# Optimization experiments

Hardware: AMD Instinct MI355X
Metric: run time of the kernel (lower is better)

The kernel has to match this reference:

```python
"""One inference step of a 2-layer hybrid streaming encoder trunk, run for two request groups that share one set of weights.

Layer pattern: even layers = forgetting attention (FoX, 8 heads) || multi-scale causal pooling mixer (4 channel groups) as parallel head groups behind one combined input projection and one output projection; odd layers = stick-breaking attention (16 heads). Every layer is followed by a squared-ReLU MLP. Each sub-layer: RMSNorm -> adaLN shift/scale from c -> sub-layer -> gated residual add. One final RMSNorm.

Inputs:
  x_prompt (BATCH, SEQ, D_MODEL)          first SEQ frames of BATCH new streams (positions 0..SEQ-1)
  x_sample (DEC_BATCH, DEC_SEQ, D_MODEL)  next frames of DEC_BATCH running streams (positions PAST_LEN..)
  c_prompt (BATCH, D_MODEL), c_sample (DEC_BATCH, D_MODEL)  per-sequence conditioning vectors
  cache_fox_k, cache_fox_v (N_AB, DEC_BATCH, PAST_LEN, H_A, DH)   FoX K/V rows
  cache_fox_logf (N_AB, DEC_BATCH, PAST_LEN, H_A)                 FoX per-row log forget values
  state_pool (N_AB, DEC_BATCH, POOL_HIST, B_WIDTH)                last 15 pooling-input rows
  cache_sb_k, cache_sb_v (N_C, DEC_BATCH, PAST_LEN, H_C, DH)      stick-breaking K/V rows
  followed by the weights.
Returns the tuple
  (y_prompt (BATCH, SEQ, D_MODEL), y_sample (DEC_BATCH, DEC_SEQ, D_MODEL),
   fox_k_p, fox_v_p (N_AB, BATCH, SEQ, H_A, DH), fox_logf_p (N_AB, BATCH, SEQ, H_A),
   pool_p (N_AB, BATCH, POOL_HIST, B_WIDTH), sb_k_p, sb_v_p (N_C, BATCH, SEQ, H_C, DH),
   fox_k_s, fox_v_s (N_AB, DEC_BATCH, DEC_SEQ, H_A, DH), fox_logf_s (N_AB, DEC_BATCH, DEC_SEQ, H_A),
   pool_s (N_AB, DEC_BATCH, POOL_HIST, B_WIDTH), sb_k_s, sb_v_s (N_C, DEC_BATCH, DEC_SEQ, H_C, DH)).
"""
import jax, jax.numpy as jnp
from jax import lax

D_MODEL = 1024
BATCH = 2
SEQ = 8192
DEPTH = 2
DEC_BATCH = 16
DEC_SEQ = 16
PAST_LEN = 4096

Q_BLOCK = 128
DH = 64
H_A = 8
A_WIDTH = H_A * DH
B_WIDTH = D_MODEL - A_WIDTH
POOL_WINDOWS = (2, 4, 8, 16)
N_POOL_GROUPS = len(POOL_WINDOWS)
POOL_GC = B_WIDTH // N_POOL_GROUPS
POOL_HIST = max(POOL_WINDOWS) - 1
H_C = D_MODEL // DH
D_FF = 4 * D_MODEL
N_AB = (DEPTH + 1) // 2
N_C = DEPTH // 2
AB_IN = 3 * A_WIDTH + H_A + B_WIDTH
EPS = 1e-6


def _rmsnorm(x, g):
    xf = x.astype(jnp.float32)
    y = xf * lax.rsqrt(jnp.mean(xf * xf, axis=-1, keepdims=True) + EPS)
    return (y * g.astype(jnp.float32)).astype(x.dtype)


def _sq_relu_mlp(h, w_up, w_down):
    return jnp.square(jax.nn.relu(h @ w_up)) @ w_down


def _fox_attend(q, fq, q_pos, k, v, fk, k_pos):
    s = jnp.einsum("bqhd,bkhd->bhqk", q, k).astype(jnp.float32) * (DH ** -0.5)
    s = s + jnp.swapaxes(fq, 1, 2)[..., :, None] - jnp.swapaxes(fk, 1, 2)[..., None, :]
    mask = k_pos[None, :] <= q_pos[:, None]
    p = jax.nn.softmax(jnp.where(mask, s, -jnp.inf), axis=-1)
    return jnp.einsum("bhqk,bkhd->bqhd", p.astype(v.dtype), v)


def _sb_attend(q, q_pos, k, v, k_pos):
    z = jnp.einsum("bqhd,bkhd->bhqk", q, k).astype(jnp.float32) * (DH ** -0.5)
    valid = k_pos[None, :] < q_pos[:, None]
    log1m = jnp.where(valid, jax.nn.log_sigmoid(-z), 0.0)
    later = lax.cumsum(log1m, axis=3, reverse=True) - log1m
    a = jnp.where(valid, jnp.exp(jax.nn.log_sigmoid(z) + later), 0.0)
    return jnp.einsum("bhqk,bkhd->bqhd", a.astype(v.dtype), v)


def _query_blocks(attend, q_side, q_pos, kv_side):
    b, l = q_side[0].shape[:2]
    nb = l // Q_BLOCK
    qs = tuple(jnp.moveaxis(a.reshape((b, nb, Q_BLOCK) + a.shape[2:]), 1, 0) for a in q_side)
    ps = q_pos.reshape(nb, Q_BLOCK)
    out = lax.map(lambda blk: attend(*blk[0], blk[1], *kv_side), (qs, ps))
    return jnp.moveaxis(out, 0, 1).reshape((b, l) + out.shape[3:])


def _multiscale_pool(u, u_hist, p0):
    b, l, _ = u.shape
    u_ext = jnp.concatenate([u_hist.astype(u.dtype), u], axis=1)
    csum = jnp.cumsum(u_ext.astype(jnp.float32), axis=1)
    csum = jnp.concatenate([jnp.zeros((b, 1, B_WIDTH), jnp.float32), csum], axis=1)
    end = csum[:, POOL_HIST + 1:POOL_HIST + 1 + l]
    pos = p0 + jnp.arange(l)
    means = []
    for g, w in enumerate(POOL_WINDOWS):
        sl = slice(g * POOL_GC, (g + 1) * POOL_GC)
        start = csum[:, POOL_HIST + 1 - w:POOL_HIST + 1 - w + l, sl]
        cnt = jnp.minimum(pos + 1, w).astype(jnp.float32)[None, :, None]
        means.append((end[..., sl] - start) / cnt)
    pooled = jnp.concatenate(means, axis=-1) - u.astype(jnp.float32)
    return pooled.astype(u.dtype), u_ext[:, -POOL_HIST:]


def _ab_mixer(h, w_in, b_f, w_pool, pool_scale, w_out, past):
    b, l, _ = h.shape
    proj = h @ w_in
    q, k, v, f_logit, u = jnp.split(proj, [A_WIDTH, 2 * A_WIDTH, 3 * A_WIDTH, 3 * A_WIDTH + H_A], axis=-1)
    q = q.reshape(b, l, H_A, DH)
    k = k.reshape(b, l, H_A, DH)
    v = v.reshape(b, l, H_A, DH)
    logf = jax.nn.log_sigmoid((f_logit + b_f).astype(jnp.float32))
    if past is None:
        p0 = 0
        fcum = jnp.cumsum(logf, axis=1)
        pos = jnp.arange(l)
        a_out = _query_blocks(_fox_attend, (q, fcum), pos, (k, v, fcum, pos))
        u_hist = jnp.zeros((b, POOL_HIST, B_WIDTH), u.dtype)
    else:
        pk, pv, plogf, u_hist = past
        p0 = pk.shape[1]
        k_all = jnp.concatenate([pk.astype(k.dtype), k], axis=1)
        v_all = jnp.concatenate([pv.astype(v.dtype), v], axis=1)
        fcum = jnp.cumsum(jnp.concatenate([plogf.astype(jnp.float32), logf], axis=1), axis=1)
        k_pos = jnp.arange(p0 + l)
        q_pos = p0 + jnp.arange(l)
        a_out = _fox_attend(q, fcum[:, p0:], q_pos, k_all, v_all, fcum, k_pos)
    pooled, new_rows = _multiscale_pool(u, u_hist, p0)
    pooled = jnp.einsum("blgc,gce->blge", pooled.reshape(b, l, N_POOL_GROUPS, POOL_GC), w_pool)
    pooled = pooled.reshape(b, l, B_WIDTH) * pool_scale
    y = jnp.concatenate([a_out.reshape(b, l, A_WIDTH), pooled], axis=-1) @ w_out
    return y, (k, v, logf, new_rows)


def _sb_mixer(h, w_in, w_out, past):
    b, l, _ = h.shape
    q, k, v = jnp.split(h @ w_in, 3, axis=-1)
    q = q.reshape(b, l, H_C, DH)
    k = k.reshape(b, l, H_C, DH)
    v = v.reshape(b, l, H_C, DH)
    if past is None:
        pos = jnp.arange(l)
        out = _query_blocks(_sb_attend, (q,), pos, (k, v, pos))
    else:
        pk, pv = past
        p0 = pk.shape[1]
        k_all = jnp.concatenate([pk.astype(k.dtype), k], axis=1)
        v_all = jnp.concatenate([pv.astype(v.dtype), v], axis=1)
        out = _sb_attend(q, p0 + jnp.arange(l), k_all, v_all, jnp.arange(p0 + l))
    return out.reshape(b, l, D_MODEL) @ w_out, (k, v)


def _trunk(x, c, past, w_ada, b_ada, norm_g, w_in_ab, b_forget, w_pool, pool_scale,
           w_out_ab, w_in_sb, w_out_sb, w_up, w_down, final_g):
    fk_l, fv_l, fl_l, pool_l, sk_l, sv_l = [], [], [], [], [], []
    cond = jax.nn.silu(c)
    for i in range(DEPTH):
        j = i // 2
        mod = cond @ w_ada[i] + b_ada[i]
        sh1, sc1, g1, sh2, sc2, g2 = (m[:, None, :] for m in jnp.split(mod, 6, axis=-1))
        h = _rmsnorm(x, norm_g[i, 0]) * (1 + sc1) + sh1
        if i % 2 == 0:
            lp = None if past is None else (past[0][j], past[1][j], past[2][j], past[3][j])
            y, (k, v, lf, rows) = _ab_mixer(h, w_in_ab[j], b_forget[j], w_pool[j], pool_scale[j], w_out_ab[j], lp)
            fk_l.append(k)
            fv_l.append(v)
            fl_l.append(lf)
            pool_l.append(rows)
        else:
            lp = None if past is None else (past[4][j], past[5][j])
            y, (k, v) = _sb_mixer(h, w_in_sb[j], w_out_sb[j], lp)
            sk_l.append(k)
            sv_l.append(v)
        x = x + g1 * y
        h = _rmsnorm(x, norm_g[i, 1]) * (1 + sc2) + sh2
        x = x + g2 * _sq_relu_mlp(h, w_up[i], w_down[i])
    states = (jnp.stack(fk_l), jnp.stack(fv_l), jnp.stack(fl_l), jnp.stack(pool_l), jnp.stack(sk_l), jnp.stack(sv_l))
    return _rmsnorm(x, final_g), states


def setup_inputs(seed: int = 0) -> dict:
    key = jax.random.key(seed)
    ks = jax.random.split(key, 24)

    def nrm(k, shape, scale):
        return jax.random.normal(k, shape, jnp.float32) * scale

    return {
        "x_prompt": nrm(ks[0], (BATCH, SEQ, D_MODEL), 1.0),
        "x_sample": nrm(ks[1], (DEC_BATCH, DEC_SEQ, D_MODEL), 1.0),
        "c_prompt": nrm(ks[2], (BATCH, D_MODEL), 1.0),
        "c_sample": nrm(ks[3], (DEC_BATCH, D_MODEL), 1.0),
        "cache_fox_k": nrm(ks[4], (N_AB, DEC_BATCH, PAST_LEN, H_A, DH), 1.0),
        "cache_fox_v": nrm(ks[5], (N_AB, DEC_BATCH, PAST_LEN, H_A, DH), 1.0),
        "cache_fox_logf": jax.nn.log_sigmoid(2.0 + nrm(ks[6], (N_AB, DEC_BATCH, PAST_LEN, H_A), 1.0)),
        "state_pool": nrm(ks[7], (N_AB, DEC_BATCH, POOL_HIST, B_WIDTH), 1.0),
        "cache_sb_k": nrm(ks[8], (N_C, DEC_BATCH, PAST_LEN, H_C, DH), 1.0),
        "cache_sb_v": nrm(ks[9], (N_C, DEC_BATCH, PAST_LEN, H_C, DH), 1.0),
        "w_ada": nrm(ks[10], (DEPTH, D_MODEL, 6 * D_MODEL), 0.5 * D_MODEL ** -0.5),
        "b_ada": nrm(ks[11], (DEPTH, 6 * D_MODEL), 0.02),
        "norm_g": 1.0 + nrm(ks[12], (DEPTH, 2, D_MODEL), 0.1),
        "w_in_ab": nrm(ks[13], (N_AB, D_MODEL, AB_IN), D_MODEL ** -0.5),
        "b_forget": 2.0 + nrm(ks[14], (N_AB, H_A), 0.5),
        "w_pool": nrm(ks[15], (N_AB, N_POOL_GROUPS, POOL_GC, POOL_GC), POOL_GC ** -0.5),
        "pool_scale": 1.0 + nrm(ks[16], (N_AB, B_WIDTH), 0.1),
        "w_out_ab": nrm(ks[17], (N_AB, D_MODEL, D_MODEL), D_MODEL ** -0.5),
        "w_in_sb": nrm(ks[18], (N_C, D_MODEL, 3 * D_MODEL), D_MODEL ** -0.5),
        "w_out_sb": nrm(ks[19], (N_C, D_MODEL, D_MODEL), D_MODEL ** -0.5),
        "w_up": nrm(ks[20], (DEPTH, D_MODEL, D_FF), D_MODEL ** -0.5),
        "w_down": nrm(ks[21], (DEPTH, D_FF, D_MODEL), D_FF ** -0.5),
        "final_g": 1.0 + nrm(ks[22], (D_MODEL,), 0.1),
    }


def reference(x_prompt, x_sample, c_prompt, c_sample, cache_fox_k, cache_fox_v, cache_fox_logf,
              state_pool, cache_sb_k, cache_sb_v, w_ada, b_ada, norm_g, w_in_ab, b_forget, w_pool,
              pool_scale, w_out_ab, w_in_sb, w_out_sb, w_up, w_down, final_g):
    y_prompt, (fk_p, fv_p, fl_p, pool_p, sk_p, sv_p) = _trunk(
        x_prompt, c_prompt, None, w_ada, b_ada, norm_g, w_in_ab, b_forget, w_pool, pool_scale,
        w_out_ab, w_in_sb, w_out_sb, w_up, w_down, final_g)
    past = (cache_fox_k, cache_fox_v, cache_fox_logf, state_pool, cache_sb_k, cache_sb_v)
    y_sample, (fk_s, fv_s, fl_s, pool_s, sk_s, sv_s) = _trunk(
        x_sample, c_sample, past, w_ada, b_ada, norm_g, w_in_ab, b_forget, w_pool, pool_scale,
        w_out_ab, w_in_sb, w_out_sb, w_up, w_down, final_g)
    return (y_prompt, y_sample, fk_p, fv_p, fl_p, pool_p, sk_p, sv_p, fk_s, fv_s, fl_s, pool_s, sk_s, sv_s)
```

## Files before the change

kernel.hip:

```cpp
#include <hip/hip_runtime.h>
#include <hip/hip_cooperative_groups.h>
#include <cstdio>
#include <cstdint>
namespace cg = cooperative_groups;
__device__ __forceinline__ int tid_l() { int t = threadIdx.x; asm volatile("" : "+v"(t)); return t; }
namespace pg8 {
#define PG8_LAS __attribute__((address_space(3)))
typedef unsigned short bf16_t;
typedef short bf16x8 __attribute__((ext_vector_type(8)));
typedef float f32x4 __attribute__((ext_vector_type(4)));
typedef unsigned u32x4 __attribute__((ext_vector_type(4)));
constexpr int BM = 256, BK = 64, HALF = 128, HTB = HALF * BK * 2  , STAGE_BYTES = 8 * HTB, NXCD = 8, WGM = 8;

__host__ __device__ __forceinline__ int lds_byte(int r, int c) { const int st = (r >> 4) * 2 + (c >> 5), rr = r & 15, cc = c & 31, ob = rr * 64 + cc * 2; return st * 1024 + (ob ^ (((ob >> 9) & 1) << 5)); }
__host__ __device__ __forceinline__ void stage_rc(int b, int& R, int& C) { const int st = b / 1024, sb = b % 1024, swz = sb ^ (((sb >> 9) & 1) << 5); R = (st >> 1) * 16 + swz / 64; C = (st & 1) * 32 + (swz % 64) / 2; }
__host__ __device__ __forceinline__ int perm32(int rho) { const int n = rho >> 4, i = rho & 15; return 8 * (i >> 2) + 4 * n + (i & 3); }

struct Unit { int pm, pn; };
struct Gemm { const bf16_t* A; const bf16_t* Bt; int M, N, K; };

struct StaticOrder {
    int nM, nN, nwg, G, c;
    __host__ __device__ void init(int M, int N, int G_, int c_) { nM = M / BM; nN = N / BM; nwg = nM * nN; G = G_; c = c_; }
    __host__ __device__ bool next(int i, Unit& u) const {
        const long L = (long)i * G + c; if (L >= nwg) return false;
        int wgid = (int)L; { const int q = nwg / NXCD, r = nwg % NXCD, xcd = wgid % NXCD, off = wgid / NXCD; wgid = (xcd < r ? xcd * (q + 1) : r * (q + 1) + (xcd - r) * q) + off; }
        const int nig = WGM * nN, gid = wgid / nig, fm = gid * WGM, gsz = (nM - fm) < WGM ? (nM - fm) : WGM;
        u.pm = fm + ((wgid % nig) % gsz); u.pn = (wgid % nig) / gsz; return true;
    }
    __device__ __forceinline__ void a_ready(const Unit&) const {}
    __device__ __forceinline__ void done(const Unit&) const {}
};

__device__ __forceinline__ unsigned cvt_pk_bf16(float lo, float hi) { unsigned r; asm volatile("v_cvt_pk_bf16_f32 %0, %1, %2" : "=v"(r) : "v"(lo), "v"(hi)); return r; }
template <class Epi, class Sched, bool ALIGN_EPI = false, bool SP2 = false>
__device__ __forceinline__ void gemm_phase(PG8_LAS unsigned char* lds, const Gemm g, const Sched& S, const Epi& E) {
    const int tid = tid_l(), wid = __builtin_amdgcn_readfirstlane(tid >> 6), lane = tid & 63, wr = wid >> 2, wc = wid & 3, fr = lane & 15, fq = lane >> 4;
    const int K = g.K, nt = K / BK;
    unsigned voffA[2], voffB[2];
#pragma unroll
    for (int i = 0; i < 2; ++i) { int R, C; stage_rc(tid * 16 + i * 8192, R, C); const int Rb = Epi::PERM ? ((R & ~31) + perm32(R & 31)) : R;
        voffA[i] = (unsigned)(R * K + C) * 2u; voffB[i] = (unsigned)(Rb * K + C) * 2u; }
    const size_t kstep = (size_t)(BK * 2);
    const size_t hstep = (size_t)HALF * K * 2;
    const size_t tstep = 2 * hstep;
    const unsigned ldsw = (unsigned)wid * 1024u;
    const int aoff = lds_byte(wr * 64 + fr, fq * 8), boff = lds_byte(wc * 32 + fr, fq * 8);
#define PG8_SA(b, h) (((b) * 2 + (h)) * HTB)
#define PG8_SB(b, h) ((4 + (b) * 2 + (h)) * HTB)
#define PG8_STAGE(bufoff, gbase, voff) do { _Pragma("unroll") for (int _i = 0; _i < 2; ++_i) \
        __builtin_amdgcn_global_load_lds((const unsigned*)((const char*)(gbase) + (voff)[_i]), (PG8_LAS unsigned*)(lds + (bufoff) + ldsw + _i * 8192), 16, 0, 0); } while (0)
#define PG8_LDA(dst, b, h) do { _Pragma("unroll") for (int m = 0; m < 4; ++m) _Pragma("unroll") for (int k = 0; k < 2; ++k) dst[m][k] = *(const PG8_LAS bf16x8*)(lds + PG8_SA(b, h) + aoff + m * 2048 + k * 1024); } while (0)
#define PG8_LDB(dst, b, h) do { _Pragma("unroll") for (int n = 0; n < 2; ++n) _Pragma("unroll") for (int k = 0; k < 2; ++k) dst[n][k] = *(const PG8_LAS bf16x8*)(lds + PG8_SB(b, h) + boff + n * 2048 + k * 1024); } while (0)
#define PG8_MMA(ai, bj, At, Bt) do { __builtin_amdgcn_s_setprio(1); _Pragma("unroll") for (int m = 0; m < 4; ++m) _Pragma("unroll") for (int n = 0; n < 2; ++n) _Pragma("unroll") for (int k = 0; k < 2; ++k) \
        acc[ai][bj][m][n] = __builtin_amdgcn_mfma_f32_16x16x32_bf16(Bt[n][k], At[m][k], acc[ai][bj][m][n], 0, 0, 0); __builtin_amdgcn_s_setprio(0); } while (0)
#define PG8_WAIT_V(n) asm volatile("s_waitcnt vmcnt(" #n ")" ::: "memory")
#define PG8_WAIT_L(n) asm volatile("s_waitcnt lgkmcnt(" #n ")" ::: "memory")
#define PG8_BAR __builtin_amdgcn_s_barrier()
#define PG8_SCHED __builtin_amdgcn_sched_barrier(0)
    Unit cur, nxt; int ui = 0;
    if (!S.next(0, cur)) return;
    f32x4 acc[2][2][4][2];
#pragma unroll
    for (int a = 0; a < 2; ++a)
#pragma unroll
        for (int b = 0; b < 2; ++b)
#pragma unroll
            for (int m = 0; m < 4; ++m)
#pragma unroll
                for (int n = 0; n < 2; ++n) acc[a][b][m][n] = (f32x4){0.f, 0.f, 0.f, 0.f};
    bf16x8 At[4][2], B0[2][2], B1[2][2];
    const char* cA = (const char*)g.A + (size_t)cur.pm * tstep; const char* cB = (const char*)g.Bt + (size_t)cur.pn * tstep;
    S.a_ready(cur);
    if constexpr (SP2) {
        PG8_STAGE(PG8_SB(0, 0), cB, voffB); PG8_STAGE(PG8_SB(0, 1), cB + hstep, voffB); PG8_STAGE(PG8_SA(0, 0), cA, voffA); PG8_STAGE(PG8_SA(0, 1), cA + hstep, voffA);
        if (wr == 1) PG8_BAR;
        PG8_WAIT_V(2); PG8_BAR;
        PG8_STAGE(PG8_SB(1, 0), cB + kstep, voffB); PG8_STAGE(PG8_SA(1, 0), cA + kstep, voffA); PG8_STAGE(PG8_SB(1, 1), cB + hstep + kstep, voffB);
        PG8_WAIT_V(6); PG8_BAR;
    } else {
        PG8_STAGE(PG8_SB(0, 0), cB, voffB); PG8_STAGE(PG8_SA(0, 0), cA, voffA); PG8_STAGE(PG8_SB(0, 1), cB + hstep, voffB); PG8_STAGE(PG8_SA(0, 1), cA + hstep, voffA);
        if (wr == 1) PG8_BAR;
        PG8_WAIT_V(4); PG8_BAR;
        PG8_STAGE(PG8_SB(1, 0), cB + kstep, voffB); PG8_STAGE(PG8_SA(1, 0), cA + kstep, voffA); PG8_STAGE(PG8_SB(1, 1), cB + hstep + kstep, voffB);
        PG8_WAIT_V(6); PG8_BAR;
    }
    for (;;) {
        const bool has_next = S.next(ui + 1, nxt);
        const char* nA = has_next ? (const char*)g.A + (size_t)nxt.pm * tstep : cA; const char* nB = has_next ? (const char*)g.Bt + (size_t)nxt.pn * tstep : cB;
        for (int t = 0; t < nt; t += 2) {
            const bool last = (t == nt - 2);
            const char* a1 = cA + (size_t)(t + 1) * kstep;
            const char* a2 = last ? nA : cA + (size_t)(t + 2) * kstep; const char* b2 = last ? nB : cB + (size_t)(t + 2) * kstep;
            const char* a3 = a2 + kstep; const char* b3 = b2 + kstep;
            if (last && has_next) S.a_ready(nxt);
            if constexpr (SP2) {
            PG8_LDB(B0, 0, 0); PG8_LDB(B1, 0, 1); PG8_SCHED; PG8_LDA(At, 0, 0); PG8_STAGE(PG8_SA(1, 1), a1 + hstep, voffA);
            PG8_WAIT_V(8); PG8_WAIT_L(0); PG8_BAR; PG8_MMA(0, 0, At, B0); PG8_MMA(0, 1, At, B1); PG8_BAR; PG8_SCHED;
            PG8_LDA(At, 0, 1); PG8_STAGE(PG8_SB(0, 0), b2, voffB); PG8_STAGE(PG8_SB(0, 1), b2 + hstep, voffB); PG8_STAGE(PG8_SA(0, 0), a2, voffA);
            PG8_WAIT_V(8); PG8_WAIT_L(0); PG8_BAR; PG8_MMA(1, 0, At, B0); PG8_MMA(1, 1, At, B1); PG8_BAR; PG8_SCHED;
            PG8_LDB(B0, 1, 0); PG8_LDB(B1, 1, 1); PG8_SCHED; PG8_LDA(At, 1, 0); PG8_STAGE(PG8_SA(0, 1), a2 + hstep, voffA);
            PG8_WAIT_V(8); PG8_WAIT_L(0); PG8_BAR; PG8_MMA(0, 0, At, B0); PG8_MMA(0, 1, At, B1); PG8_BAR; PG8_SCHED;
            PG8_LDA(At, 1, 1); PG8_STAGE(PG8_SB(1, 0), b3, voffB); PG8_STAGE(PG8_SB(1, 1), b3 + hstep, voffB); PG8_STAGE(PG8_SA(1, 0), a3, voffA);
            PG8_WAIT_V(8); PG8_WAIT_L(0); PG8_BAR; PG8_MMA(1, 0, At, B0); PG8_MMA(1, 1, At, B1); PG8_BAR; PG8_SCHED;
            } else {
            PG8_LDB(B0, 0, 0); PG8_SCHED; PG8_LDA(At, 0, 0); PG8_STAGE(PG8_SA(1, 1), a1 + hstep, voffA);
            PG8_WAIT_L(8); PG8_BAR; PG8_WAIT_L(0); PG8_MMA(0, 0, At, B0); PG8_BAR; PG8_SCHED;
            PG8_LDB(B1, 0, 1); PG8_STAGE(PG8_SB(0, 0), b2, voffB);
            PG8_BAR; PG8_WAIT_L(0); PG8_MMA(0, 1, At, B1); PG8_BAR;
            PG8_LDA(At, 0, 1); PG8_STAGE(PG8_SA(0, 0), a2, voffA);
            PG8_BAR; PG8_WAIT_L(0); PG8_MMA(1, 0, At, B0); PG8_BAR; PG8_SCHED;
            PG8_STAGE(PG8_SB(0, 1), b2 + hstep, voffB);
            PG8_WAIT_V(6); PG8_BAR; PG8_MMA(1, 1, At, B1); PG8_BAR;
            PG8_LDB(B0, 1, 0); PG8_SCHED; PG8_LDA(At, 1, 0); PG8_STAGE(PG8_SA(0, 1), a2 + hstep, voffA);
            PG8_WAIT_L(8); PG8_BAR; PG8_WAIT_L(0); PG8_MMA(0, 0, At, B0); PG8_BAR; PG8_SCHED;
            PG8_LDB(B1, 1, 1); PG8_STAGE(PG8_SB(1, 0), b3, voffB);
            PG8_BAR; PG8_WAIT_L(0); PG8_MMA(0, 1, At, B1); PG8_BAR;
            PG8_LDA(At, 1, 1); PG8_STAGE(PG8_SA(1, 0), a3, voffA);
            PG8_BAR; PG8_WAIT_L(0); PG8_MMA(1, 0, At, B0); PG8_BAR; PG8_SCHED;
            PG8_STAGE(PG8_SB(1, 1), b3 + hstep, voffB);
            PG8_WAIT_V(6); PG8_BAR; PG8_MMA(1, 1, At, B1); PG8_BAR;
            }
        }
        if constexpr (ALIGN_EPI) { if (wr == 0) PG8_BAR; }
        if constexpr (!Epi::AFTER_DRAIN) { E(acc, cur, wr, wc, fr, fq); S.done(cur); }
        if (!has_next) break;
#pragma unroll
        for (int a = 0; a < 2; ++a)
#pragma unroll
            for (int b = 0; b < 2; ++b)
#pragma unroll
                for (int m = 0; m < 4; ++m)
#pragma unroll
                    for (int n = 0; n < 2; ++n) acc[a][b][m][n] = (f32x4){0.f, 0.f, 0.f, 0.f};
        cur = nxt; cA = nA; cB = nB; ++ui;
        if constexpr (ALIGN_EPI) { if (wr == 1) PG8_BAR; }
    }
    PG8_WAIT_V(0);
    if constexpr (!ALIGN_EPI) { if (wr == 0) PG8_BAR; }
    PG8_BAR;
    if constexpr (Epi::AFTER_DRAIN) { E.fused(acc, cur, wr, wc, fr, fq, lds, wid, lane); S.done(cur); }
#undef PG8_SA
#undef PG8_SB
#undef PG8_STAGE
#undef PG8_LDA
#undef PG8_LDB
#undef PG8_MMA
#undef PG8_WAIT_V
#undef PG8_WAIT_L
#undef PG8_BAR
#undef PG8_SCHED
}
}

#define LAS __attribute__((address_space(3)))
typedef unsigned short bf16_t;
typedef short bf16x8 __attribute__((ext_vector_type(8)));
typedef short s16x4 __attribute__((ext_vector_type(4)));
typedef float f32x4 __attribute__((ext_vector_type(4)));
typedef float f32x16 __attribute__((ext_vector_type(16)));
typedef unsigned u32x4 __attribute__((ext_vector_type(4)));
typedef unsigned u32x2 __attribute__((ext_vector_type(2)));
typedef float f32x2_t __attribute__((ext_vector_type(2)));
typedef __bf16 bf16x2_t __attribute__((ext_vector_type(2)));

constexpr int TP = 16384, TS = 256, TT = TP + TS, DM = 1024, DFF = 4096;
constexpr int SEQ = 8192, PAST = 4096, LPAD = 4160, NSEQ = 18;
constexpr float LOG2E = 1.4426950408889634f;
constexpr int NTHR = 512, NWV = 8;
constexpr int LDS_RING = 131072, LDS_BYTES = LDS_RING + 1024;

struct Params {
    const float *x_prompt, *x_sample, *c_prompt, *c_sample, *cfk, *cfv, *cfl, *spool, *csk, *csv;
    const float *w_ada, *b_ada, *norm_g, *w_in_ab, *b_forget, *w_pool, *pool_scale, *w_out_ab, *w_in_sb, *w_out_sb, *w_up, *w_down, *final_g;
    float *y_p, *y_s, *fk_p, *fv_p, *fl_p, *pool_p, *sk_p, *sv_p, *fk_s, *fv_s, *fl_s, *pool_s, *sk_s, *sv_s;
    unsigned* ctl; float *mod, *Wf, *Fp, *Fs;
    bf16_t *Wab, *Woab, *Wsb, *Wosb, *Wup, *Wdn, *XN;
    float* X; bf16_t *Q, *Kp, *Vp; float* U; bf16_t *CAT, *H;
};

#define DI __device__ __forceinline__
DI unsigned cvtpk(float lo, float hi) { f32x2_t v = {lo, hi}; bf16x2_t b = __builtin_convertvector(v, bf16x2_t); return __builtin_bit_cast(unsigned, b); }
DI int seq_of(int t) { return t < TP ? (t >> 13) : 2 + ((t - TP) >> 4); }
DI float wave_sum(float v) {
#pragma unroll
    for (int o = 1; o < 64; o <<= 1) v += __shfl_xor(v, o);
    return v;
}
DI void st_bf4(bf16_t* p, f32x4 v) { u32x2 w; w.x = cvtpk(v[0], v[1]); w.y = cvtpk(v[2], v[3]); *(u32x2*)p = w; }
#define LDS_WAIT() asm volatile("s_waitcnt lgkmcnt(0)" ::: "memory")

DI void tr_item(const float* W, int ldw, int k0, int c0, bf16_t* WT, int ldt, int r0, int kd0, LAS float* scr, int lane) {
#pragma unroll 8
    for (int i = 0; i < 32; ++i) { const int kk = 2 * i + (lane >> 5); scr[kk * 33 + (lane & 31)] = W[(size_t)(k0 + kk) * ldw + c0 + (lane & 31)]; }
    LDS_WAIT();
    const int c = lane & 7;
#pragma unroll
    for (int j = 0; j < 4; ++j) { const int n = (lane >> 3) + 8 * j; const LAS float* s = scr + (8 * c) * 33 + n;
        u32x4 o; o.x = cvtpk(s[0 * 33], s[1 * 33]); o.y = cvtpk(s[2 * 33], s[3 * 33]); o.z = cvtpk(s[4 * 33], s[5 * 33]); o.w = cvtpk(s[6 * 33], s[7 * 33]);
        *(u32x4*)(WT + (size_t)(r0 + n) * ldt + kd0 + 8 * c) = o; }
    LDS_WAIT();
}

DI void phase0(const Params& p, LAS unsigned char* lds) {
    const int tid = tid_l(), lane = tid & 63, wave = tid >> 6;
    if ((int)blockIdx.x < 192) {
        LAS float* cond = (LAS float*)lds;
        LAS float* red = (LAS float*)(lds + 73728);
        for (int i = tid; i < NSEQ * 1024; i += NTHR) { const int s = i >> 10, k = i & 1023; const float c = s < 2 ? p.c_prompt[s * 1024 + k] : p.c_sample[(s - 2) * 1024 + k]; cond[i] = c / (1.0f + expf(-c)); }
        __syncthreads();
        for (int item = blockIdx.x; item < 192; item += gridDim.x) {
            const int layer = item / 96, col0 = (item % 96) * 64, quad = tid & 15, kc = tid >> 4;
            float acc[NSEQ][4];
#pragma unroll
            for (int s = 0; s < NSEQ; ++s) { acc[s][0] = 0.f; acc[s][1] = 0.f; acc[s][2] = 0.f; acc[s][3] = 0.f; }
            const float* wp = p.w_ada + ((size_t)layer * 1024 + kc * 32) * 6144 + col0 + 4 * quad;
#pragma unroll 4
            for (int kk = 0; kk < 32; ++kk) { const f32x4 w = *(const f32x4*)(wp + (size_t)kk * 6144);
#pragma unroll
                for (int s = 0; s < NSEQ; ++s) { const float cs = cond[s * 1024 + kc * 32 + kk]; acc[s][0] += cs * w[0]; acc[s][1] += cs * w[1]; acc[s][2] += cs * w[2]; acc[s][3] += cs * w[3]; } }
#pragma unroll
            for (int s = 0; s < NSEQ; ++s)
#pragma unroll
                for (int j = 0; j < 4; ++j) { float v = acc[s][j]; v += __shfl_xor(v, 16); v += __shfl_xor(v, 32); if (lane < 16) red[((wave * 16 + quad) * NSEQ + s) * 4 + j] = v; }
            __syncthreads();
            for (int o = tid; o < 16 * NSEQ * 4; o += NTHR) { const int qd = o / (NSEQ * 4), rem = o % (NSEQ * 4), s = rem >> 2, j = rem & 3; float sum = 0.f;
#pragma unroll
                for (int w = 0; w < 8; ++w) sum += red[((w * 16 + qd) * NSEQ + s) * 4 + j];
                const int col = col0 + 4 * qd + j; p.mod[((size_t)layer * NSEQ + s) * 6144 + col] = sum + p.b_ada[layer * 6144 + col]; }
            __syncthreads();
        }
    }
    for (int it = (int)gridDim.x - 1 - (int)blockIdx.x; it < 128; it += gridDim.x) {
        const int g = it >> 5, rem = it & 31, cblk = rem >> 1, n = (rem & 1) * 512 + tid;
        LAS float* wps = (LAS float*)lds;
        __syncthreads();
        for (int i = tid; i < 1024; i += NTHR) { const int j = i >> 7, e = i & 127; wps[i] = p.w_pool[((g * 128) + cblk * 8 + j) * 128 + e] * p.pool_scale[128 * g + e]; }
        __syncthreads();
        float acc[8];
#pragma unroll
        for (int j = 0; j < 8; ++j) acc[j] = 0.f;
        const float* wo = p.w_out_ab + (size_t)(512 + 128 * g) * 1024 + n;
#pragma unroll 8
        for (int e = 0; e < 128; ++e) { const float wv = wo[(size_t)e * 1024];
#pragma unroll
            for (int j = 0; j < 8; ++j) acc[j] += wps[j * 128 + e] * wv; }
        u32x4 o; o.x = cvtpk(acc[0], acc[1]); o.y = cvtpk(acc[2], acc[3]); o.z = cvtpk(acc[4], acc[5]); o.w = cvtpk(acc[6], acc[7]);
        *(u32x4*)(p.Woab + (size_t)n * 1024 + 512 + 128 * g + cblk * 8) = o;
    }
    for (int i = blockIdx.x * NTHR + tid; i < 8192; i += gridDim.x * NTHR) { const int h = i >> 10, k = i & 1023; p.Wf[i] = p.w_in_ab[(size_t)k * 2056 + 1536 + h]; }
    __syncthreads();
    LAS float* scr = (LAS float*)(lds + wave * 16384);
    const int gw = blockIdx.x * NWV + wave, NGW = gridDim.x * NWV;
    constexpr int NITEMS = 1024 + 256 + 1536 + 512 + 4096 + 4096;
    for (int it = gw; it < NITEMS; it += NGW) {
        int r = it;
        if (r < 1024) { const int kb = r >> 6, n0 = (r & 63) * 32, c0 = n0 < 1536 ? n0 : n0 + 8; tr_item(p.w_in_ab, 2056, kb * 64, c0, p.Wab, 1024, n0, kb * 64, scr, lane); continue; } r -= 1024;
        if (r < 256) { const int kb = r >> 5, n0 = (r & 31) * 32; tr_item(p.w_out_ab, 1024, kb * 64, n0, p.Woab, 1024, n0, kb * 64, scr, lane); continue; } r -= 256;
        if (r < 1536) { const int kb = r / 96, n0 = (r % 96) * 32; tr_item(p.w_in_sb, 3072, kb * 64, n0, p.Wsb, 1024, n0, kb * 64, scr, lane); continue; } r -= 1536;
        if (r < 512) { const int kb = r >> 5, n0 = (r & 31) * 32; tr_item(p.w_out_sb, 1024, kb * 64, n0, p.Wosb, 1024, n0, kb * 64, scr, lane); continue; } r -= 512;
        if (r < 4096) { const int layer = r >> 11, r2 = r & 2047, kb = r2 >> 7, n0 = (r2 & 127) * 32;
            tr_item(p.w_up + (size_t)layer * 1024 * 4096, 4096, kb * 64, n0, p.Wup + (size_t)layer * 4096 * 1024, 1024, n0, kb * 64, scr, lane); continue; } r -= 4096;
        { const int layer = r >> 11, r2 = r & 2047, kb = r2 >> 5, n0 = (r2 & 31) * 32;
            tr_item(p.w_down + (size_t)layer * 4096 * 1024, 1024, kb * 64, n0, p.Wdn + (size_t)layer * 1024 * 4096, 4096, n0, kb * 64, scr, lane); }
    }
}

template <bool FLOGIT>
DI void norm_phase(const Params& p, int layer, int which, const float* xin_p, const float* xin_s) {
    const int tid = tid_l(), lane = tid & 63, wave = tid >> 6;
    const int gw = blockIdx.x * NWV + wave, NGW = gridDim.x * NWV;
    const float* gptr = p.norm_g + (layer * 2 + which) * 1024;
    for (int t = gw; t < TT; t += NGW) {
        const float* xr = t < TP ? xin_p + (size_t)t * 1024 : xin_s + (size_t)(t - TP) * 1024;
        const float* md = p.mod + ((size_t)layer * NSEQ + seq_of(t)) * 6144 + (which ? 3072 : 0);
        f32x4 v[4]; float ss = 0.f;
#pragma unroll
        for (int j = 0; j < 4; ++j) { v[j] = *(const f32x4*)(xr + 4 * lane + 256 * j); ss += (v[j][0] * v[j][0] + v[j][1] * v[j][1]) + (v[j][2] * v[j][2] + v[j][3] * v[j][3]); }
        const float rstd = 1.0f / sqrtf(wave_sum(ss) * (1.0f / 1024.0f) + 1e-6f);
        float fd[8];
#pragma unroll
        for (int h = 0; h < 8; ++h) fd[h] = 0.f;
#pragma unroll
        for (int j = 0; j < 4; ++j) { const int col = 4 * lane + 256 * j;
            const f32x4 g = *(const f32x4*)(gptr + col), sh = *(const f32x4*)(md + col), sc = *(const f32x4*)(md + 1024 + col);
            f32x4 y;
#pragma unroll
            for (int e = 0; e < 4; ++e) y[e] = (v[j][e] * rstd * g[e]) * (1.0f + sc[e]) + sh[e];
            st_bf4(p.XN + (size_t)t * 1024 + col, y);
            if (FLOGIT) {
#pragma unroll
                for (int h = 0; h < 8; ++h) { const f32x4 w = *(const f32x4*)(p.Wf + h * 1024 + col); fd[h] += (y[0] * w[0] + y[1] * w[1]) + (y[2] * w[2] + y[3] * w[3]); } }
        }
        if (FLOGIT) {
            float mine = 0.f;
#pragma unroll
            for (int h = 0; h < 8; ++h) { const float s = wave_sum(fd[h]); if (lane == h) mine = s; }
            if (lane < 8) { const float z = mine + p.b_forget[lane]; const float lf = fminf(z, 0.f) - log1pf(expf(-fabsf(z)));
                if (t < TP) p.fl_p[(size_t)t * 8 + lane] = lf; else p.fl_s[(size_t)(t - TP) * 8 + lane] = lf; }
        }
    }
}
DI void final_norm_phase(const Params& p) {
    const int tid = tid_l(), lane = tid & 63, wave = tid >> 6;
    const int gw = blockIdx.x * NWV + wave, NGW = gridDim.x * NWV;
    for (int t = gw; t < TT; t += NGW) {
        const float* xr = p.X + (size_t)t * 1024; float* yr = t < TP ? p.y_p + (size_t)t * 1024 : p.y_s + (size_t)(t - TP) * 1024;
        f32x4 v[4]; float ss = 0.f;
#pragma unroll
        for (int j = 0; j < 4; ++j) { v[j] = *(const f32x4*)(xr + 4 * lane + 256 * j); ss += (v[j][0] * v[j][0] + v[j][1] * v[j][1]) + (v[j][2] * v[j][2] + v[j][3] * v[j][3]); }
        const float rstd = 1.0f / sqrtf(wave_sum(ss) * (1.0f / 1024.0f) + 1e-6f);
#pragma unroll
        for (int j = 0; j < 4; ++j) { const int col = 4 * lane + 256 * j; const f32x4 g = *(const f32x4*)(p.final_g + col); f32x4 y;
#pragma unroll
            for (int e = 0; e < 4; ++e) y[e] = v[j][e] * rstd * g[e];
            *(f32x4*)(yr + col) = y; }
    }
}

struct EmitQkvAB { bf16_t *Q, *Kp, *Vp; float *U, *fk_p, *fv_p, *fk_s, *fv_s;
    DI void emit(int t, int c, f32x4 v) const {
        if (c < 512) { st_bf4(Q + (size_t)t * 512 + c, v * (0.125f * LOG2E)); }
        else if (c < 1024) { const int cc = c - 512; if (t < TP) { st_bf4(Kp + (size_t)t * 512 + cc, v); *(f32x4*)(fk_p + (size_t)t * 512 + cc) = v; } else *(f32x4*)(fk_s + (size_t)(t - TP) * 512 + cc) = v; }
        else if (c < 1536) { const int cc = c - 1024; if (t < TP) { st_bf4(Vp + (size_t)t * 512 + cc, v); *(f32x4*)(fv_p + (size_t)t * 512 + cc) = v; } else *(f32x4*)(fv_s + (size_t)(t - TP) * 512 + cc) = v; }
        else { *(f32x4*)(U + (size_t)t * 512 + (c - 1536)) = v; }
    } };
struct EmitQkvSB { bf16_t *Q, *Kp, *Vp; float *sk_p, *sv_p, *sk_s, *sv_s;
    DI void emit(int t, int c, f32x4 v) const {
        if (c < 1024) { st_bf4(Q + (size_t)t * 1024 + c, v * (0.125f * LOG2E)); }
        else if (c < 2048) { const int cc = c - 1024; if (t < TP) { st_bf4(Kp + (size_t)t * 1024 + cc, v); *(f32x4*)(sk_p + (size_t)t * 1024 + cc) = v; } else *(f32x4*)(sk_s + (size_t)(t - TP) * 1024 + cc) = v; }
        else { const int cc = c - 2048; if (t < TP) { st_bf4(Vp + (size_t)t * 1024 + cc, v); *(f32x4*)(sv_p + (size_t)t * 1024 + cc) = v; } else *(f32x4*)(sv_s + (size_t)(t - TP) * 1024 + cc) = v; }
    } };
struct EmitRes { const float* xin_p; const float* xin_s; const float* modg; float* X;
    DI void emit(int t, int c, f32x4 v) const {
        const float* xr = t < TP ? xin_p + (size_t)t * 1024 : xin_s + (size_t)(t - TP) * 1024;
        const f32x4 x = *(const f32x4*)(xr + c), g = *(const f32x4*)(modg + (size_t)seq_of(t) * 6144 + c);
        *(f32x4*)(X + (size_t)t * 1024 + c) = x + g * v;
    } };
struct EmitUp { bf16_t* H;
    DI void emit(int t, int c, f32x4 v) const { f32x4 r;
#pragma unroll
        for (int e = 0; e < 4; ++e) { const float a = fmaxf(v[e], 0.f); r[e] = a * a; }
        st_bf4(H + (size_t)t * 4096 + c, r); } };

template <class F> struct EpiEmit {
    static constexpr bool PERM = false, AFTER_DRAIN = false;
    F f;
    DI void operator()(const pg8::f32x4 (&acc)[2][2][4][2], const pg8::Unit& u, int wr, int wc, int fr, int fq) const {
        const int row0 = u.pm * 256 + wr * 64 + fr, col0 = u.pn * 256 + wc * 32 + 4 * fq;
#pragma unroll
        for (int ai = 0; ai < 2; ++ai)
#pragma unroll
            for (int m = 0; m < 4; ++m)
#pragma unroll
                for (int bj = 0; bj < 2; ++bj)
#pragma unroll
                    for (int n = 0; n < 2; ++n) f.emit(row0 + ai * 128 + m * 16, col0 + bj * 128 + n * 16, acc[ai][bj][m][n]);
    }
};

template <class F, int KS>
DI void skinny_gemm(LAS unsigned char* lds, const bf16_t* A, const bf16_t* Bt, int N, int K, const F& f) {
    const int tid = tid_l(), lane = tid & 63, wave = tid >> 6, fr = lane & 15, fq = lane >> 4;
    constexpr int WPB = 8 / KS;
    const int wsub = wave % WPB, kh = wave / WPB, Kh = K / KS;
    LAS f32x4* red = (LAS f32x4*)lds;
    for (int item0 = blockIdx.x * WPB; item0 < N; item0 += gridDim.x * WPB) {
        const int item = item0 + wsub, rb = item & 15, cb = item >> 4;
        const bf16_t* ap = A + (size_t)(rb * 16 + fr) * K + kh * Kh + 8 * fq;
        const bf16_t* bp = Bt + (size_t)(cb * 16 + fr) * K + kh * Kh + 8 * fq;
        f32x4 acc = {0.f, 0.f, 0.f, 0.f};
        for (int ks = 0; ks < Kh; ks += 512) {
            bf16x8 a[16], b[16];
#pragma unroll
            for (int i = 0; i < 16; ++i) { a[i] = *(const bf16x8*)(ap + ks + 32 * i); b[i] = *(const bf16x8*)(bp + ks + 32 * i); }
#pragma unroll
            for (int i = 0; i < 16; ++i) acc = __builtin_amdgcn_mfma_f32_16x16x32_bf16(b[i], a[i], acc, 0, 0, 0);
        }
        if (KS == 2) { if (kh == 1) red[wsub * 64 + lane] = acc; __syncthreads(); if (kh == 0) acc = acc + red[wsub * 64 + lane]; }
        if (kh == 0) f.emit(TP + rb * 16 + fr, cb * 16 + 4 * fq, acc);
        if (KS == 2) __syncthreads();
    }
}

template <class F>
DI void gemm_all(LAS unsigned char* lds, const bf16_t* A, const bf16_t* Bt, int N, int K, const F& f) {
    { pg8::Gemm g{A, Bt, TP, N, K}; pg8::StaticOrder S; S.init(TP, N, (int)gridDim.x, (int)blockIdx.x);
      EpiEmit<F> E{f};
      pg8::gemm_phase<EpiEmit<F>, pg8::StaticOrder, true, true>(lds, g, S, E); }
    __syncthreads();
    if (K > 1024) skinny_gemm<F, 2>(lds, A + (size_t)TP * K, Bt, N, K, f); else skinny_gemm<F, 1>(lds, A + (size_t)TP * K, Bt, N, K, f);
}

template <int PER>
DI void scan_item(LAS unsigned char* lds, const float* src_a, int na, const float* src_b, int ntot, int stride, float* dst, int ndst) {
    const int tid = tid_l(), lane = tid & 63, wave = tid >> 6;
    LAS float* wt = (LAS float*)lds;
    float v[PER]; float tot = 0.f;
#pragma unroll
    for (int i = 0; i < PER; ++i) { const int pos = tid * PER + i; float x = 0.f; if (pos < na) x = src_a[(size_t)pos * stride]; else if (pos < ntot) x = src_b[(size_t)(pos - na) * stride]; tot += x; v[i] = tot; }
    float inc = tot;
#pragma unroll
    for (int o = 1; o < 64; o <<= 1) { const float t = __shfl_up(inc, o); if (lane >= o) inc += t; }
    __syncthreads();
    if (lane == 63) wt[wave] = inc;
    __syncthreads();
    float base = 0.f;
#pragma unroll
    for (int w = 0; w < 8; ++w) if (w < wave) base += wt[w];
    const float ex = base + inc - tot;
#pragma unroll
    for (int i = 0; i < PER; ++i) { const int pos = tid * PER + i; if (pos < ntot) dst[pos] = ex + v[i]; else if (pos < ndst) dst[pos] = 0.f; }
}
DI void phase3(const Params& p, LAS unsigned char* lds) {
    const int tid = tid_l();
    for (int it = blockIdx.x; it < 144; it += gridDim.x) {
        if (it < 16) { scan_item<16>(lds, p.fl_p + (size_t)(it >> 3) * SEQ * 8 + (it & 7), SEQ, nullptr, SEQ, 8, p.Fp + (size_t)it * SEQ, SEQ); }
        else { const int bh = it - 16, b = bh >> 3, h = bh & 7;
            scan_item<9>(lds, p.cfl + (size_t)b * PAST * 8 + h, PAST, p.fl_s + (size_t)b * 16 * 8 + h, PAST + 16, 8, p.Fs + (size_t)bh * LPAD, LPAD); }
    }
    for (int i = blockIdx.x * NTHR + tid; i < TT * 128; i += gridDim.x * NTHR) {
        const int t = i >> 7, c = (i & 127) * 4, g = c >> 7, w = 2 << g;
        const f32x4 u = *(const f32x4*)(p.U + (size_t)t * 512 + c);
        f32x4 sum = u; float cnt;
        if (t < TP) { const int pos = t & (SEQ - 1); const int nw = pos + 1 < w ? pos + 1 : w; cnt = (float)nw;
            for (int k = 1; k < nw; ++k) sum += *(const f32x4*)(p.U + (size_t)(t - k) * 512 + c);
            if (pos >= SEQ - 15) *(f32x4*)(p.pool_p + ((size_t)(t >> 13) * 15 + (pos - (SEQ - 15))) * 512 + c) = u;
        } else { const int b = (t - TP) >> 4, loc = (t - TP) & 15; cnt = (float)w;
            for (int k = 1; k < w; ++k) { const int li = loc - k; sum += li >= 0 ? *(const f32x4*)(p.U + (size_t)(t - k) * 512 + c) : *(const f32x4*)(p.spool + ((size_t)b * 15 + 15 + li) * 512 + c); }
            if (loc >= 1) *(f32x4*)(p.pool_s + ((size_t)b * 15 + loc - 1) * 512 + c) = u;
        }
        f32x4 r;
#pragma unroll
        for (int e = 0; e < 4; ++e) r[e] = sum[e] / cnt - u[e];
        st_bf4(p.CAT + (size_t)t * 1024 + 512 + c, r);
    }
}

constexpr int AKS = 9216;
constexpr int ABUF = 2 * AKS + 256;
#define MFMA32(a, b, c) __builtin_amdgcn_mfma_f32_32x32x16_bf16((a), (b), (c), 0, 0, 0)
DI float max3f(float a, float b, float c) { float r; asm("v_max3_f32 %0, %1, %2, %3" : "=v"(r) : "v"(a), "v"(b), "v"(c)); return r; }
DI bf16x8 pack8(const f32x16& s, int base) { u32x4 w; w.x = cvtpk(s[base], s[base + 1]); w.y = cvtpk(s[base + 2], s[base + 3]); w.z = cvtpk(s[base + 4], s[base + 5]); w.w = cvtpk(s[base + 6], s[base + 7]); return __builtin_bit_cast(bf16x8, w); }
#define TR4(O) "ds_read_b64_tr_b16 %" #O ", %16 offset:"
#define TR16(v, addr) asm volatile( \
    "ds_read_b64_tr_b16 %0, %16\n\tds_read_b64_tr_b16 %1, %16 offset:64\n\tds_read_b64_tr_b16 %2, %16 offset:576\n\tds_read_b64_tr_b16 %3, %16 offset:640\n\t" \
    "ds_read_b64_tr_b16 %4, %16 offset:1152\n\tds_read_b64_tr_b16 %5, %16 offset:1216\n\tds_read_b64_tr_b16 %6, %16 offset:1728\n\tds_read_b64_tr_b16 %7, %16 offset:1792\n\t" \
    "ds_read_b64_tr_b16 %8, %16 offset:2304\n\tds_read_b64_tr_b16 %9, %16 offset:2368\n\tds_read_b64_tr_b16 %10, %16 offset:2880\n\tds_read_b64_tr_b16 %11, %16 offset:2944\n\t" \
    "ds_read_b64_tr_b16 %12, %16 offset:3456\n\tds_read_b64_tr_b16 %13, %16 offset:3520\n\tds_read_b64_tr_b16 %14, %16 offset:4032\n\tds_read_b64_tr_b16 %15, %16 offset:4096" \
    : "=&v"(v[0]), "=&v"(v[1]), "=&v"(v[2]), "=&v"(v[3]), "=&v"(v[4]), "=&v"(v[5]), "=&v"(v[6]), "=&v"(v[7]), "=&v"(v[8]), "=&v"(v[9]), "=&v"(v[10]), "=&v"(v[11]), "=&v"(v[12]), "=&v"(v[13]), "=&v"(v[14]), "=&v"(v[15]) \
    : "v"(addr) : "memory")
#define TRWAIT(v) asm volatile("s_waitcnt lgkmcnt(0)" : "+v"(v[0]), "+v"(v[1]), "+v"(v[2]), "+v"(v[3]), "+v"(v[4]), "+v"(v[5]), "+v"(v[6]), "+v"(v[7]), "+v"(v[8]), "+v"(v[9]), "+v"(v[10]), "+v"(v[11]), "+v"(v[12]), "+v"(v[13]), "+v"(v[14]), "+v"(v[15]) :: "memory")

template <int MODE>
DI void s_tile(LAS unsigned char* lds, unsigned kaddr, unsigned faddr, const bf16x8 (&qf)[4], f32x16& s0, f32x16& s1) {
    if (MODE == 0) {
#pragma unroll
        for (int g = 0; g < 4; ++g) { const f32x4 f0 = *(const LAS f32x4*)(lds + faddr + 16 * g), f1 = *(const LAS f32x4*)(lds + faddr + 64 + 16 * g);
#pragma unroll
            for (int r = 0; r < 4; ++r) { s0[4 * g + r] = f0[r]; s1[4 * g + r] = f1[r]; } }
    } else {
#pragma unroll
        for (int i = 0; i < 16; ++i) { s0[i] = 0.f; s1[i] = 0.f; }
    }
#pragma unroll
    for (int s = 0; s < 4; ++s) { const bf16x8 k0 = *(const LAS bf16x8*)(lds + kaddr + s * 32), k1 = *(const LAS bf16x8*)(lds + kaddr + 16 * 144 + s * 32);
        s0 = MFMA32(k0, qf[s], s0); s1 = MFMA32(k1, qf[s], s1); }
}
DI float fox_max(f32x16& s0, f32x16& s1, bool domask, int kpos0, int qpos) {
    if (domask) {
#pragma unroll
        for (int i = 0; i < 16; ++i) { if (kpos0 + i > qpos) s0[i] = -INFINITY; if (kpos0 + 16 + i > qpos) s1[i] = -INFINITY; }
    }
    float tmax = fmaxf(s0[0], s1[0]);
#pragma unroll
    for (int i = 1; i < 16; ++i) tmax = max3f(tmax, s0[i], s1[i]);
    return fmaxf(tmax, __shfl_xor(tmax, 32));
}
DI void fox_rest(f32x16& s0, f32x16& s1, f32x16& o0, f32x16& o1, float& m_run, float& l_run, float tmax) {
    const float m_new = fmaxf(m_run, tmax);
    if (__builtin_amdgcn_ballot_w64(m_new - m_run > 8.0f) != 0ull) {
        const float alpha = __builtin_amdgcn_exp2f(m_run - m_new);
        m_run = m_new; l_run *= alpha;
#pragma unroll
        for (int i = 0; i < 16; ++i) { o0[i] *= alpha; o1[i] *= alpha; }
    }
    float ls = 0.f;
#pragma unroll
    for (int i = 0; i < 16; ++i) { const float p0 = __builtin_amdgcn_exp2f(s0[i] - m_run), p1 = __builtin_amdgcn_exp2f(s1[i] - m_run); s0[i] = p0; s1[i] = p1; ls += p0 + p1; }
    l_run += ls;
}
DI void sb_weights(f32x16& s0, f32x16& s1, float& R, bool domask, int kpos0, int qpos, int hh) {
#pragma unroll
    for (int i = 0; i < 16; ++i) { s0[i] = __builtin_amdgcn_rcpf(1.0f + __builtin_amdgcn_exp2f(s0[i])); s1[i] = __builtin_amdgcn_rcpf(1.0f + __builtin_amdgcn_exp2f(s1[i])); }
    if (domask) {
#pragma unroll
        for (int i = 0; i < 16; ++i) { if (kpos0 + i >= qpos) s0[i] = 1.0f; if (kpos0 + 16 + i >= qpos) s1[i] = 1.0f; }
    }
    float c = 1.0f;
#pragma unroll
    for (int i = 15; i >= 0; --i) { const float cn = c * s1[i]; s1[i] = c - cn; c = cn; }
#pragma unroll
    for (int i = 15; i >= 0; --i) { const float cn = c * s0[i]; s0[i] = c - cn; c = cn; }
    const float cp = __shfl_xor(c, 32);
    const float scale = hh == 0 ? R * cp : R;
#pragma unroll
    for (int i = 0; i < 16; ++i) { s0[i] *= scale; s1[i] *= scale; }
    R = R * (c * cp);
}
DI void pv_tile(const s16x4 (&v)[16], const f32x16& s0, const f32x16& s1, f32x16& o0, f32x16& o1) {
    bf16x8 pf;
    pf = pack8(s0, 0); o0 = MFMA32(__builtin_shufflevector(v[0], v[2], 0, 1, 2, 3, 4, 5, 6, 7), pf, o0); o1 = MFMA32(__builtin_shufflevector(v[1], v[3], 0, 1, 2, 3, 4, 5, 6, 7), pf, o1);
    pf = pack8(s0, 8); o0 = MFMA32(__builtin_shufflevector(v[4], v[6], 0, 1, 2, 3, 4, 5, 6, 7), pf, o0); o1 = MFMA32(__builtin_shufflevector(v[5], v[7], 0, 1, 2, 3, 4, 5, 6, 7), pf, o1);
    pf = pack8(s1, 0); o0 = MFMA32(__builtin_shufflevector(v[8], v[10], 0, 1, 2, 3, 4, 5, 6, 7), pf, o0); o1 = MFMA32(__builtin_shufflevector(v[9], v[11], 0, 1, 2, 3, 4, 5, 6, 7), pf, o1);
    pf = pack8(s1, 8); o0 = MFMA32(__builtin_shufflevector(v[12], v[14], 0, 1, 2, 3, 4, 5, 6, 7), pf, o0); o1 = MFMA32(__builtin_shufflevector(v[13], v[15], 0, 1, 2, 3, 4, 5, 6, 7), pf, o1);
}
DI void attn_store(bf16_t* op, const f32x16& o0, const f32x16& o1) {
#pragma unroll
    for (int g = 0; g < 4; ++g) { u32x2 w0, w1; w0.x = cvtpk(o0[4 * g], o0[4 * g + 1]); w0.y = cvtpk(o0[4 * g + 2], o0[4 * g + 3]); w1.x = cvtpk(o1[4 * g], o1[4 * g + 1]); w1.y = cvtpk(o1[4 * g + 2], o1[4 * g + 3]);
        *(u32x2*)(op + 8 * g) = w0; *(u32x2*)(op + 32 + 8 * g) = w1; }
}

template <int MODE>
DI void tile_compute(unsigned va, f32x16& c0, f32x16& c1, f32x16& o0, f32x16& o1, float& m_run, float& l_run, float& R, bool domask, int kpos0, int qpos, int hh) {
    if (MODE == 0) {
        const float tmax = fox_max(c0, c1, domask, kpos0, qpos);
        if (__builtin_amdgcn_ballot_w64(tmax - m_run > -126.0f) == 0ull) return;
        s16x4 v[16];
        TR16(v, va);
        fox_rest(c0, c1, o0, o1, m_run, l_run, tmax);
        TRWAIT(v);
        pv_tile(v, c0, c1, o0, o1);
    } else {
        if (__builtin_amdgcn_ballot_w64(R != 0.f) == 0ull) return;
        s16x4 v[16];
        TR16(v, va);
        sb_weights(c0, c1, R, domask, kpos0, qpos, hh);
        TRWAIT(v);
        pv_tile(v, c0, c1, o0, o1);
    }
}
DI void sb_post(LAS unsigned char* lds, int t, int wave, int lane, float R) { if (lane == 0) *(LAS unsigned*)(lds + LDS_RING + 64 + (t & 1) * 32 + wave * 4) = (__builtin_amdgcn_ballot_w64(R != 0.f) != 0ull) ? 1u : 0u; }
DI bool sb_all_done(LAS unsigned char* lds, int t) { const LAS u32x4* fp = (const LAS u32x4*)(lds + LDS_RING + 64 + (t & 1) * 32); const u32x4 a = fp[0], b = fp[1];
    return __builtin_amdgcn_readfirstlane((a.x | a.y | a.z | a.w) | (b.x | b.y | b.z | b.w)) == 0u; }

template <int MODE, bool DIAG>
DI void prompt_iter(LAS unsigned char* lds, unsigned ldsb, int t, int jt_w, int qpos, int hh, const bf16x8 (&qf)[4], unsigned kofs, unsigned fofs, unsigned vofs,
                    f32x16& c0, f32x16& c1, f32x16& n0, f32x16& n1, f32x16& o0, f32x16& o1, float& m_run, float& l_run, float& R) {
    if (t >= 1 && (!DIAG || t - 1 <= jt_w)) { const unsigned bo = ((t - 1) % 3) * ABUF; s_tile<MODE>(lds, bo + kofs, bo + fofs, qf, n0, n1); }
    if (!DIAG || t <= jt_w) tile_compute<MODE>(ldsb + (t % 3) * ABUF + vofs, c0, c1, o0, o1, m_run, l_run, R, DIAG && (t == jt_w), 64 * t + 32 * hh, qpos, hh);
}
template <int MODE, int H>
DI void attn_prompt(const Params& p, LAS unsigned char* lds, int b, int head, int qb) {
    constexpr int PITCH = H * 64;
    const int tid = tid_l(), lane = tid & 63, wave = tid >> 6, l31 = lane & 31, hh = lane >> 5;
    const int row = tid >> 3, ch = tid & 7;
    const int top = 4 * qb + 3, jt_w = 4 * qb + (wave >> 1), qpos = 256 * qb + 32 * wave + l31, qrow = b * SEQ + qpos;
    bf16x8 qf[4];
    { const bf16_t* qp = p.Q + (size_t)qrow * PITCH + head * 64 + 8 * hh;
#pragma unroll
      for (int s = 0; s < 4; ++s) qf[s] = *(const bf16x8*)(qp + 16 * s); }
    const float* Fh = p.Fp + (size_t)(b * 8 + (MODE == 0 ? head : 0)) * SEQ;
    float fref = 0.f; if (MODE == 0) fref = Fh[256 * qb];
    f32x16 o0, o1;
#pragma unroll
    for (int i = 0; i < 16; ++i) { o0[i] = 0.f; o1[i] = 0.f; }
    float m_run = -INFINITY, l_run = 0.f, R = 1.0f;
    u32x4 kA, vA, kB, vB; float fA = 0.f, fB = 0.f;
    const bf16_t* kg = p.Kp + (size_t)(b * SEQ + row) * PITCH + head * 64 + ch * 8;
    const bf16_t* vg = p.Vp + (size_t)(b * SEQ + row) * PITCH + head * 64 + ch * 8;
#define PL_LOAD(JT, KR, VR, FR) do { const int jt_ = (JT); KR = *(const u32x4*)(kg + (size_t)jt_ * 64 * PITCH); VR = *(const u32x4*)(vg + (size_t)jt_ * 64 * PITCH); \
        if (MODE == 0 && tid < 64) FR = (fref - Fh[64 * jt_ + tid]) * LOG2E; } while (0)
#define PL_STORE(JT, KR, VR, FR) do { const unsigned bo_ = (unsigned)(((JT) % 3) * ABUF); *(LAS u32x4*)(lds + bo_ + row * 144 + ch * 16) = KR; *(LAS u32x4*)(lds + bo_ + AKS + row * 144 + ch * 16) = VR; \
        if (MODE == 0 && tid < 64) *(LAS float*)(lds + bo_ + 2 * AKS + tid * 4) = FR; } while (0)
#define PL_STAGE(T, KR, VR, FR) do { if ((T) >= 2) PL_STORE((T) - 2, KR, VR, FR); if ((T) >= 4) PL_LOAD((T) - 4, KR, VR, FR); } while (0)
    const unsigned ldsb = (unsigned)(uintptr_t)lds;
    const unsigned krow = 32 * ((l31 >> 2) & 1) + 4 * (l31 >> 3) + (l31 & 3);
    const unsigned kofs = krow * 144 + hh * 16, fofs = 2 * AKS + hh * 128;
    const unsigned vofs = AKS + (32 * hh + ((lane & 15) >> 2)) * 144 + 32 * ((lane >> 4) & 1) + 8 * (lane & 3);
    __syncthreads();
    PL_LOAD(top, kA, vA, fA); PL_LOAD(top - 1, kB, vB, fB);
    PL_STORE(top, kA, vA, fA); PL_STORE(top - 1, kB, vB, fB);
    PL_LOAD(top - 2, kA, vA, fA); PL_LOAD(top - 3, kB, vB, fB);
    __syncthreads();
    f32x16 sa0, sa1, sb0, sb1;
#pragma unroll
    for (int i = 0; i < 16; ++i) { sa0[i] = 0.f; sa1[i] = 0.f; sb0[i] = 0.f; sb1[i] = 0.f; }
    if (top <= jt_w) s_tile<MODE>(lds, (top % 3) * ABUF + kofs, (top % 3) * ABUF + fofs, qf, sa0, sa1);
    bool done = false;
#define PL_ITER(T, DG, KR, VR, FR, C0, C1, N0, N1) do { PL_STAGE(T, KR, VR, FR); \
        prompt_iter<MODE, DG>(lds, ldsb, (T), jt_w, qpos, hh, qf, kofs, fofs, vofs, C0, C1, N0, N1, o0, o1, m_run, l_run, R); \
        if (MODE == 1) sb_post(lds, (T), wave, lane, R); \
        __syncthreads(); \
        if (MODE == 1) done = sb_all_done(lds, (T)); } while (0)
    for (int t = top; t >= 4 * qb && !done; t -= 2) {
        PL_ITER(t, true, kA, vA, fA, sa0, sa1, sb0, sb1);
        if (done) break;
        PL_ITER(t - 1, true, kB, vB, fB, sb0, sb1, sa0, sa1);
    }
    for (int t = 4 * qb - 1; t >= 1 && !done; t -= 2) {
        PL_ITER(t, false, kA, vA, fA, sa0, sa1, sb0, sb1);
        if (done) break;
        PL_ITER(t - 1, false, kB, vB, fB, sb0, sb1, sa0, sa1);
    }
#undef PL_ITER
#undef PL_LOAD
#undef PL_STORE
#undef PL_STAGE
    if (MODE == 0) { const float lt = l_run + __shfl_xor(l_run, 32); const float inv = 1.0f / lt;
#pragma unroll
        for (int i = 0; i < 16; ++i) { o0[i] *= inv; o1[i] *= inv; } }
    attn_store(p.CAT + (size_t)qrow * 1024 + head * 64 + 4 * hh, o0, o1);
}

template <int MODE, int H>
DI void attn_sample(const Params& p, LAS unsigned char* lds, int b, int ub) {
    constexpr int SBUF = 4 * AKS;
    const int tid = tid_l(), lane = tid & 63, wave = tid >> 6, l31 = lane & 31, hh = lane >> 5;
    const int row = tid >> 3, ch = tid & 7;
    const int slot = wave & 3, head = 4 * ub + slot, qpos = PAST + (lane & 15), qrow = TP + 16 * b + (lane & 15);
    const bool active = wave < 4;
    const float* cK = MODE == 0 ? p.cfk : p.csk; const float* cV = MODE == 0 ? p.cfv : p.csv;
    const float* nK = MODE == 0 ? p.fk_s : p.sk_s; const float* nV = MODE == 0 ? p.fv_s : p.sv_s;
    bf16x8 qf[4];
    { const bf16_t* qp = p.Q + (size_t)qrow * (H * 64) + head * 64 + 8 * hh;
#pragma unroll
      for (int s = 0; s < 4; ++s) qf[s] = *(const bf16x8*)(qp + 16 * s); }
    const float* Fl = p.Fs + (size_t)(b * 8 + (MODE == 0 ? 4 * ub + (tid >> 6) : 0)) * LPAD;
    float fref = 0.f; if (MODE == 0 && tid < 256) fref = Fl[PAST];
    f32x16 o0, o1;
#pragma unroll
    for (int i = 0; i < 16; ++i) { o0[i] = 0.f; o1[i] = 0.f; }
    float m_run = -INFINITY, l_run = 0.f, R = 1.0f;
    float freg = 0.f; f32x4 kr[4][2], vr[4][2];
#define SL_LOAD(JT) do { const int jt_ = (JT); \
        _Pragma("unroll") for (int i = 0; i < 4; ++i) { const int hd = 4 * ub + i; \
            if (jt_ < 64) { const size_t off = ((size_t)(b * PAST + 64 * jt_ + row) * H + hd) * 64 + 8 * ch; \
                kr[i][0] = *(const f32x4*)(cK + off); kr[i][1] = *(const f32x4*)(cK + off + 4); vr[i][0] = *(const f32x4*)(cV + off); vr[i][1] = *(const f32x4*)(cV + off + 4); } \
            else if (row < 16) { const size_t off = ((size_t)(b * 16 + row) * H + hd) * 64 + 8 * ch; \
                kr[i][0] = *(const f32x4*)(nK + off); kr[i][1] = *(const f32x4*)(nK + off + 4); vr[i][0] = *(const f32x4*)(nV + off); vr[i][1] = *(const f32x4*)(nV + off + 4); } \
            else { kr[i][0] = (f32x4){0.f, 0.f, 0.f, 0.f}; kr[i][1] = kr[i][0]; vr[i][0] = kr[i][0]; vr[i][1] = kr[i][0]; } } \
        if (MODE == 0 && tid < 256) freg = (fref - Fl[64 * jt_ + (tid & 63)]) * LOG2E; } while (0)
#define SL_STORE() do { \
        _Pragma("unroll") for (int i = 0; i < 4; ++i) { u32x4 kk, vv; \
            kk.x = cvtpk(kr[i][0][0], kr[i][0][1]); kk.y = cvtpk(kr[i][0][2], kr[i][0][3]); kk.z = cvtpk(kr[i][1][0], kr[i][1][1]); kk.w = cvtpk(kr[i][1][2], kr[i][1][3]); \
            vv.x = cvtpk(vr[i][0][0], vr[i][0][1]); vv.y = cvtpk(vr[i][0][2], vr[i][0][3]); vv.z = cvtpk(vr[i][1][0], vr[i][1][1]); vv.w = cvtpk(vr[i][1][2], vr[i][1][3]); \
            *(LAS u32x4*)(lds + i * AKS + row * 144 + ch * 16) = kk; *(LAS u32x4*)(lds + SBUF + i * AKS + row * 144 + ch * 16) = vv; } \
        if (MODE == 0 && tid < 256) *(LAS float*)(lds + 2 * SBUF + tid * 4) = freg; } while (0)
    const unsigned ldsb = (unsigned)(uintptr_t)lds;
    const unsigned krow = 32 * ((l31 >> 2) & 1) + 4 * (l31 >> 3) + (l31 & 3);
    const unsigned kofs = slot * AKS + krow * 144 + hh * 16, fofs = 2 * SBUF + slot * 256 + hh * 128;
    const unsigned va = ldsb + SBUF + slot * AKS + (32 * hh + ((lane & 15) >> 2)) * 144 + 32 * ((lane >> 4) & 1) + 8 * (lane & 3);
    SL_LOAD(64);
    if (!active) R = 0.f;
    for (int t = 64; t >= 0; --t) {
        __syncthreads();
        if (MODE == 1 && t < 64 && sb_all_done(lds, t + 1)) break;
        SL_STORE();
        __syncthreads();
        if (t > 0) SL_LOAD(t - 1);
        if (active) {
            f32x16 s0, s1;
            s_tile<MODE>(lds, kofs, fofs, qf, s0, s1);
            tile_compute<MODE>(va, s0, s1, o0, o1, m_run, l_run, R, t == 64, 64 * t + 32 * hh, qpos, hh);
        }
        if (MODE == 1) sb_post(lds, t, wave, lane, R);
    }
#undef SL_LOAD
#undef SL_STORE
    if (MODE == 0) { const float lt = l_run + __shfl_xor(l_run, 32); const float inv = 1.0f / lt;
#pragma unroll
        for (int i = 0; i < 16; ++i) { o0[i] *= inv; o1[i] *= inv; } }
    if (active && l31 < 16) attn_store(p.CAT + (size_t)qrow * 1024 + head * 64 + 4 * hh, o0, o1);
}

template <int MODE, int H>
DI void attn_phase(const Params& p, LAS unsigned char* lds, unsigned* ctr) {
    constexpr int NS = 16 * (H / 4), NPB = 2 * H, TOTAL = NS + NPB * 32;
    volatile LAS int* slotw = (volatile LAS int*)(lds + LDS_RING);
    for (;;) {
        __syncthreads();
        if (threadIdx.x == 0) *slotw = (int)atomicAdd(ctr, 1u);
        __syncthreads();
        int u = *slotw;
        if (u >= TOTAL) break;
        if (u < NS) attn_sample<MODE, H>(p, lds, u / (H / 4), u % (H / 4));
        else { u -= NS; const int qb = 31 - u / NPB, bh = u % NPB; attn_prompt<MODE, H>(p, lds, bh / H, bh % H, qb); }
    }
}

#define XB_TMO      128
#define XB_XCNT(j)  (256  + 64 * (j))
#define XB_XSUB(j)  (1280 + 64 * (j))
#define XB_XGEN(j)  (2304 + 64 * (j))
#define XB_TOP      3328
#define XB_TOPGEN   3392
#define XCD_BAR_WORDS 3456
#define XB_SPIN_CAP (1u << 18)

__device__ __forceinline__ unsigned xb_ld(unsigned* p)              { return __hip_atomic_load(p, __ATOMIC_RELAXED, __HIP_MEMORY_SCOPE_AGENT); }
__device__ __forceinline__ unsigned xb_add(unsigned* p, unsigned v) { return __hip_atomic_fetch_add(p, v, __ATOMIC_RELAXED, __HIP_MEMORY_SCOPE_AGENT); }
__device__ __forceinline__ unsigned xb_xcc_id() { return (unsigned)__builtin_amdgcn_s_getreg((3 << 11) | 20) & 0xFu; }
#define XB_SPIN(cond, bar) do { unsigned _sp = 0; while (cond) { __builtin_amdgcn_s_sleep(1); \
    if ((++_sp & 255u) == 0u) { if (xb_ld(&(bar)[XB_TMO])) break; if (_sp > XB_SPIN_CAP) { atomicAdd(&(bar)[XB_TMO], 1u); break; } } } } while (0)

struct XcdBarrier {
    unsigned* bar; unsigned x;
    volatile LAS unsigned* st;
};

__device__ __forceinline__ XcdBarrier xcd_barrier_post(unsigned* bar, volatile LAS unsigned* st) {
    XcdBarrier b; b.bar = bar; b.x = xb_xcc_id(); b.st = st;
    if (threadIdx.x == 0) (void)xb_add(&bar[XB_XCNT(b.x)], 1u);
    return b;
}
__device__ __forceinline__ void xcd_barrier_complete(unsigned* bar, unsigned x, unsigned& nloc, unsigned& nx) {
    const unsigned G = gridDim.x * gridDim.y * gridDim.z;
    unsigned sum, cnt, mine, sp = 0u;
    for (;;) {
        sum = 0u; cnt = 0u; mine = 0u;
#pragma unroll
        for (unsigned j = 0; j < 16; ++j) { const unsigned c = xb_ld(&bar[XB_XCNT(j)]); sum += c; cnt += (c > 0u) ? 1u : 0u; mine = (j == x) ? c : mine; }
        if (sum == G) break;
        __builtin_amdgcn_s_sleep(1);
        if ((++sp & 255u) == 0u) { if (xb_ld(&bar[XB_TMO])) break; if (sp > XB_SPIN_CAP) { atomicAdd(&bar[XB_TMO], 1u); break; } }
    }
    nloc = mine > 0u ? mine : 1u; nx = cnt > 0u ? cnt : 1u;
}

__device__ __forceinline__ void xcd_barrier(const XcdBarrier& b) {
    asm volatile("s_waitcnt vmcnt(0)" ::: "memory");
    __syncthreads();
    if (threadIdx.x == 0) {
        unsigned* bar = b.bar;
        __builtin_amdgcn_s_waitcnt(0);
        unsigned nloc = b.st[0], nx = b.st[1];
        if (nloc == 0u) { xcd_barrier_complete(bar, b.x, nloc, nx); b.st[0] = nloc; b.st[1] = nx; }
        const unsigned old = xb_add(&bar[XB_XSUB(b.x)], 1u);
        const unsigned gen = old / nloc;
        if (old + 1u == (gen + 1u) * nloc) {
            __builtin_amdgcn_fence(__ATOMIC_RELEASE, "agent");
            asm volatile("s_waitcnt vmcnt(0)" ::: "memory");
            const unsigned og = xb_add(&bar[XB_TOP], 1u);
            const unsigned tg = og / nx;
            if (og + 1u == (tg + 1u) * nx) xb_add(&bar[XB_TOPGEN], 1u);
            else XB_SPIN(xb_ld(&bar[XB_TOPGEN]) == tg, bar);
            __builtin_amdgcn_fence(__ATOMIC_ACQUIRE, "agent");
            xb_add(&bar[XB_XGEN(b.x)], 1u);
            asm volatile("s_waitcnt vmcnt(0)" ::: "memory");
        } else {
            XB_SPIN(xb_ld(&bar[XB_XGEN(b.x)]) == gen, bar);
            __builtin_amdgcn_fence(__ATOMIC_ACQUIRE, "agent");
            asm volatile("s_waitcnt vmcnt(0)" ::: "memory");
        }
    }
    __syncthreads();
}

typedef const __attribute__((address_space(4))) Params* KParams;
#define LOADP(q) Params q; { KParams k_ = (KParams)__builtin_amdgcn_kernarg_segment_ptr(); asm volatile("" : "+s"(k_)); q = *k_; }
__global__ void __launch_bounds__(NTHR, 2) mega(Params p_unused) {
#if defined(__HIP_DEVICE_COMPILE__)
    extern __shared__ __attribute__((aligned(16))) unsigned char lds_raw[];
    LAS unsigned char* lds = (LAS unsigned char*)lds_raw;
    cg::grid_group grid = cg::this_grid();
    if (threadIdx.x < 2) ((volatile LAS unsigned*)(lds + LDS_RING + 16))[threadIdx.x] = 0u;
    __syncthreads();
    XcdBarrier bar;
    { LOADP(p); bar = xcd_barrier_post(p.ctl + 1024, (volatile LAS unsigned*)(lds + LDS_RING + 16)); }
#define GSYNC() xcd_barrier(bar)
    { LOADP(p); phase0(p, lds); } grid.sync();
    { LOADP(p); norm_phase<true>(p, 0, 0, p.x_prompt, p.x_sample); } GSYNC();
    { LOADP(p); EmitQkvAB e{p.Q, p.Kp, p.Vp, p.U, p.fk_p, p.fv_p, p.fk_s, p.fv_s}; gemm_all(lds, p.XN, p.Wab, 2048, 1024, e); } GSYNC();
    { LOADP(p); phase3(p, lds); } GSYNC();
    { LOADP(p); attn_phase<0, 8>(p, lds, p.ctl); } GSYNC();
    { LOADP(p); EmitRes e{p.x_prompt, p.x_sample, p.mod + 2048, p.X}; gemm_all(lds, p.CAT, p.Woab, 1024, 1024, e); } GSYNC();
    { LOADP(p); norm_phase<false>(p, 0, 1, p.X, p.X + (size_t)TP * 1024); } GSYNC();
    { LOADP(p); EmitUp e{p.H}; gemm_all(lds, p.XN, p.Wup, 4096, 1024, e); } GSYNC();
    { LOADP(p); EmitRes e{p.X, p.X + (size_t)TP * 1024, p.mod + 5120, p.X}; gemm_all(lds, p.H, p.Wdn, 1024, 4096, e); } GSYNC();
    { LOADP(p); norm_phase<false>(p, 1, 0, p.X, p.X + (size_t)TP * 1024); } GSYNC();
    { LOADP(p); EmitQkvSB e{p.Q, p.Kp, p.Vp, p.sk_p, p.sv_p, p.sk_s, p.sv_s}; gemm_all(lds, p.XN, p.Wsb, 3072, 1024, e); } GSYNC();
    { LOADP(p); attn_phase<1, 16>(p, lds, p.ctl + 64); } GSYNC();
    { LOADP(p); EmitRes e{p.X, p.X + (size_t)TP * 1024, p.mod + (size_t)NSEQ * 6144 + 2048, p.X}; gemm_all(lds, p.CAT, p.Wosb, 1024, 1024, e); } GSYNC();
    { LOADP(p); norm_phase<false>(p, 1, 1, p.X, p.X + (size_t)TP * 1024); } GSYNC();
    { LOADP(p); EmitUp e{p.H}; gemm_all(lds, p.XN, p.Wup + (size_t)4096 * 1024, 4096, 1024, e); } GSYNC();
    { LOADP(p); EmitRes e{p.X, p.X + (size_t)TP * 1024, p.mod + (size_t)NSEQ * 6144 + 5120, p.X}; gemm_all(lds, p.H, p.Wdn + (size_t)1024 * 4096, 1024, 4096, e); } GSYNC();
    { LOADP(p); final_norm_phase(p); }
#endif
}

extern "C" void kernel_launch(void* const* d_in, const int* in_sizes, int n_in, void* d_out, int out_size, void* d_ws, size_t ws_size, hipStream_t stream) {
    static int grid = 0;
    if (grid == 0) {
        int dev = 0, cus = 0, per_cu = 0;
        hipGetDevice(&dev);
        hipDeviceGetAttribute(&cus, hipDeviceAttributeMultiprocessorCount, dev);
        if (hipFuncSetAttribute((const void*)mega, hipFuncAttributeMaxDynamicSharedMemorySize, LDS_BYTES) != hipSuccess) fprintf(stderr, "kernel_launch: hipFuncSetAttribute failed\n");
        if (hipOccupancyMaxActiveBlocksPerMultiprocessor(&per_cu, (const void*)mega, NTHR, LDS_BYTES) != hipSuccess || per_cu < 1) { fprintf(stderr, "kernel_launch: occupancy query says %d\n", per_cu); per_cu = 1; }
        (void)hipGetLastError();
        if (per_cu > 1) per_cu = 1;
        grid = cus * per_cu;
        if (n_in != 23 || out_size != 68428800 || ws_size < ((size_t)446 << 20)) fprintf(stderr, "kernel_launch: unexpected sizes n_in %d out %d ws %zu\n", n_in, out_size, ws_size);
    }
    const float* const* in = (const float* const*)d_in;
    Params p{};
    p.x_prompt = in[0]; p.x_sample = in[1]; p.c_prompt = in[2]; p.c_sample = in[3]; p.cfk = in[4]; p.cfv = in[5]; p.cfl = in[6]; p.spool = in[7]; p.csk = in[8]; p.csv = in[9];
    p.w_ada = in[10]; p.b_ada = in[11]; p.norm_g = in[12]; p.w_in_ab = in[13]; p.b_forget = in[14]; p.w_pool = in[15]; p.pool_scale = in[16]; p.w_out_ab = in[17];
    p.w_in_sb = in[18]; p.w_out_sb = in[19]; p.w_up = in[20]; p.w_down = in[21]; p.final_g = in[22];
    float* o = (float*)d_out;
    p.y_p = o; p.y_s = o + 16777216; p.fk_p = o + 17039360; p.fv_p = o + 25427968; p.fl_p = o + 33816576; p.pool_p = o + 33947648; p.sk_p = o + 33963008; p.sv_p = o + 50740224;
    p.fk_s = o + 67517440; p.fv_s = o + 67648512; p.fl_s = o + 67779584; p.pool_s = o + 67781632; p.sk_s = o + 67904512; p.sv_s = o + 68166656;
    unsigned char* ws = (unsigned char*)d_ws; const size_t MB = (size_t)1 << 20;
    p.ctl = (unsigned*)ws; p.mod = (float*)(ws + 1 * MB); p.Wf = (float*)(ws + 2 * MB); p.Fp = (float*)(ws + 3 * MB); p.Fs = (float*)(ws + 4 * MB);
    p.Wab = (bf16_t*)(ws + 8 * MB); p.Woab = (bf16_t*)(ws + 12 * MB); p.Wsb = (bf16_t*)(ws + 14 * MB); p.Wosb = (bf16_t*)(ws + 20 * MB); p.Wup = (bf16_t*)(ws + 22 * MB); p.Wdn = (bf16_t*)(ws + 38 * MB);
    p.XN = (bf16_t*)(ws + 54 * MB); p.X = (float*)(ws + 87 * MB); p.Q = (bf16_t*)(ws + 152 * MB); p.Kp = (bf16_t*)(ws + 185 * MB); p.Vp = (bf16_t*)(ws + 217 * MB);
    p.U = (float*)(ws + 249 * MB); p.CAT = (bf16_t*)(ws + 282 * MB); p.H = (bf16_t*)(ws + 315 * MB);
    (void)hipMemsetAsync(ws, 0, 32768, stream);
    void* args[] = {&p};
    hipError_t e = hipLaunchCooperativeKernel((const void*)mega, dim3(grid), dim3(NTHR), args, LDS_BYTES, stream);
    if (e != hipSuccess) fprintf(stderr, "kernel_launch: cooperative launch failed: %s (grid %d)\n", hipGetErrorString(e), grid);
}
```

Measured before the change: 1.656 ms.

## Add FoX early-exit via key-norm bounds, specialized up-GEMM epilogue, batched norm rows

A per-tile running maximum of key norms is computed for the FoX prompt and sample caches in the scan phase. The FoX attention loops then stop walking back over older key tiles once the Cauchy-Schwarz bound on the logits plus the forget bias falls far below the running max, reusing the stick-breaking done-flag machinery. The up-projection GEMM gets a dedicated permuted epilogue, the norm and final-norm phases load four rows per wave before reducing, and the transpose loop is fully unrolled. The skip relies on a bound with a 126-unit exp2 margin, so it drops only contributions that are negligible in float32, and it adds extra norm work plus more LDS flag traffic.

```diff
diff --git a/kernel.hip b/kernel.hip
--- a/kernel.hip
+++ b/kernel.hip
@@ -174,7 +174,7 @@
     const float *x_prompt, *x_sample, *c_prompt, *c_sample, *cfk, *cfv, *cfl, *spool, *csk, *csv;
     const float *w_ada, *b_ada, *norm_g, *w_in_ab, *b_forget, *w_pool, *pool_scale, *w_out_ab, *w_in_sb, *w_out_sb, *w_up, *w_down, *final_g;
     float *y_p, *y_s, *fk_p, *fv_p, *fl_p, *pool_p, *sk_p, *sv_p, *fk_s, *fv_s, *fl_s, *pool_s, *sk_s, *sv_s;
-    unsigned* ctl; float *mod, *Wf, *Fp, *Fs;
+    unsigned* ctl; float *mod, *Wf, *Fp, *Fs, *KNp, *KNs;
     bf16_t *Wab, *Woab, *Wsb, *Wosb, *Wup, *Wdn, *XN;
     float* X; bf16_t *Q, *Kp, *Vp; float* U; bf16_t *CAT, *H;
 };
@@ -191,7 +191,7 @@
 #define LDS_WAIT() asm volatile("s_waitcnt lgkmcnt(0)" ::: "memory")
 
 DI void tr_item(const float* W, int ldw, int k0, int c0, bf16_t* WT, int ldt, int r0, int kd0, LAS float* scr, int lane) {
-#pragma unroll 8
+#pragma unroll 32
     for (int i = 0; i < 32; ++i) { const int kk = 2 * i + (lane >> 5); scr[kk * 33 + (lane & 31)] = W[(size_t)(k0 + kk) * ldw + c0 + (lane & 31)]; }
     LDS_WAIT();
     const int c = lane & 7;
@@ -271,50 +271,71 @@
     const int tid = tid_l(), lane = tid & 63, wave = tid >> 6;
     const int gw = blockIdx.x * NWV + wave, NGW = gridDim.x * NWV;
     const float* gptr = p.norm_g + (layer * 2 + which) * 1024;
-    for (int t = gw; t < TT; t += NGW) {
-        const float* xr = t < TP ? xin_p + (size_t)t * 1024 : xin_s + (size_t)(t - TP) * 1024;
-        const float* md = p.mod + ((size_t)layer * NSEQ + seq_of(t)) * 6144 + (which ? 3072 : 0);
-        f32x4 v[4]; float ss = 0.f;
-#pragma unroll
-        for (int j = 0; j < 4; ++j) { v[j] = *(const f32x4*)(xr + 4 * lane + 256 * j); ss += (v[j][0] * v[j][0] + v[j][1] * v[j][1]) + (v[j][2] * v[j][2] + v[j][3] * v[j][3]); }
-        const float rstd = 1.0f / sqrtf(wave_sum(ss) * (1.0f / 1024.0f) + 1e-6f);
-        float fd[8];
-#pragma unroll
-        for (int h = 0; h < 8; ++h) fd[h] = 0.f;
-#pragma unroll
-        for (int j = 0; j < 4; ++j) { const int col = 4 * lane + 256 * j;
-            const f32x4 g = *(const f32x4*)(gptr + col), sh = *(const f32x4*)(md + col), sc = *(const f32x4*)(md + 1024 + col);
-            f32x4 y;
-#pragma unroll
-            for (int e = 0; e < 4; ++e) y[e] = (v[j][e] * rstd * g[e]) * (1.0f + sc[e]) + sh[e];
-            st_bf4(p.XN + (size_t)t * 1024 + col, y);
-            if (FLOGIT) {
-#pragma unroll
-                for (int h = 0; h < 8; ++h) { const f32x4 w = *(const f32x4*)(p.Wf + h * 1024 + col); fd[h] += (y[0] * w[0] + y[1] * w[1]) + (y[2] * w[2] + y[3] * w[3]); } }
-        }
-        if (FLOGIT) {
-            float mine = 0.f;
-#pragma unroll
-            for (int h = 0; h < 8; ++h) { const float s = wave_sum(fd[h]); if (lane == h) mine = s; }
-            if (lane < 8) { const float z = mine + p.b_forget[lane]; const float lf = fminf(z, 0.f) - log1pf(expf(-fabsf(z)));
-                if (t < TP) p.fl_p[(size_t)t * 8 + lane] = lf; else p.fl_s[(size_t)(t - TP) * 8 + lane] = lf; }
+    constexpr int NR = FLOGIT ? 1 : 4;
+    for (int t0 = gw; t0 < TT; t0 += NR * NGW) {
+        f32x4 v[NR][4];
+#pragma unroll
+        for (int r = 0; r < NR; ++r) { const int t = t0 + r * NGW; const int tc = t < TT ? t : t0;
+            const float* xr = tc < TP ? xin_p + (size_t)tc * 1024 : xin_s + (size_t)(tc - TP) * 1024;
+#pragma unroll
+            for (int j = 0; j < 4; ++j) v[r][j] = *(const f32x4*)(xr + 4 * lane + 256 * j); }
+#pragma unroll
+        for (int r = 0; r < NR; ++r) { const int t = t0 + r * NGW;
+            if (t < TT) {
+                const float* md = p.mod + ((size_t)layer * NSEQ + seq_of(t)) * 6144 + (which ? 3072 : 0);
+                float ss = 0.f;
+#pragma unroll
+                for (int j = 0; j < 4; ++j) ss += (v[r][j][0] * v[r][j][0] + v[r][j][1] * v[r][j][1]) + (v[r][j][2] * v[r][j][2] + v[r][j][3] * v[r][j][3]);
+                const float rstd = 1.0f / sqrtf(wave_sum(ss) * (1.0f / 1024.0f) + 1e-6f);
+                float fd[8];
+#pragma unroll
+                for (int h = 0; h < 8; ++h) fd[h] = 0.f;
+#pragma unroll
+                for (int j = 0; j < 4; ++j) { const int col = 4 * lane + 256 * j;
+                    const f32x4 g = *(const f32x4*)(gptr + col), sh = *(const f32x4*)(md + col), sc = *(const f32x4*)(md + 1024 + col);
+                    f32x4 y;
+#pragma unroll
+                    for (int e = 0; e < 4; ++e) y[e] = (v[r][j][e] * rstd * g[e]) * (1.0f + sc[e]) + sh[e];
+                    st_bf4(p.XN + (size_t)t * 1024 + col, y);
+                    if (FLOGIT) {
+#pragma unroll
+                        for (int h = 0; h < 8; ++h) { const f32x4 w = *(const f32x4*)(p.Wf + h * 1024 + col); fd[h] += (y[0] * w[0] + y[1] * w[1]) + (y[2] * w[2] + y[3] * w[3]); } }
+                }
+                if (FLOGIT) {
+                    float mine = 0.f;
+#pragma unroll
+                    for (int h = 0; h < 8; ++h) { const float s = wave_sum(fd[h]); if (lane == h) mine = s; }
+                    if (lane < 8) { const float z = mine + p.b_forget[lane]; const float lf = fminf(z, 0.f) - log1pf(expf(-fabsf(z)));
+                        if (t < TP) p.fl_p[(size_t)t * 8 + lane] = lf; else p.fl_s[(size_t)(t - TP) * 8 + lane] = lf; }
+                }
+            }
         }
     }
 }
 DI void final_norm_phase(const Params& p) {
     const int tid = tid_l(), lane = tid & 63, wave = tid >> 6;
     const int gw = blockIdx.x * NWV + wave, NGW = gridDim.x * NWV;
-    for (int t = gw; t < TT; t += NGW) {
-        const float* xr = p.X + (size_t)t * 1024; float* yr = t < TP ? p.y_p + (size_t)t * 1024 : p.y_s + (size_t)(t - TP) * 1024;
-        f32x4 v[4]; float ss = 0.f;
-#pragma unroll
-        for (int j = 0; j < 4; ++j) { v[j] = *(const f32x4*)(xr + 4 * lane + 256 * j); ss += (v[j][0] * v[j][0] + v[j][1] * v[j][1]) + (v[j][2] * v[j][2] + v[j][3] * v[j][3]); }
-        const float rstd = 1.0f / sqrtf(wave_sum(ss) * (1.0f / 1024.0f) + 1e-6f);
-#pragma unroll
-        for (int j = 0; j < 4; ++j) { const int col = 4 * lane + 256 * j; const f32x4 g = *(const f32x4*)(p.final_g + col); f32x4 y;
-#pragma unroll
-            for (int e = 0; e < 4; ++e) y[e] = v[j][e] * rstd * g[e];
-            *(f32x4*)(yr + col) = y; }
+    for (int t0 = gw; t0 < TT; t0 += 4 * NGW) {
+        f32x4 v[4][4];
+#pragma unroll
+        for (int r = 0; r < 4; ++r) { const int t = t0 + r * NGW; const int tc = t < TT ? t : t0; const float* xr = p.X + (size_t)tc * 1024;
+#pragma unroll
+            for (int j = 0; j < 4; ++j) v[r][j] = *(const f32x4*)(xr + 4 * lane + 256 * j); }
+#pragma unroll
+        for (int r = 0; r < 4; ++r) { const int t = t0 + r * NGW;
+            if (t < TT) {
+                float* yr = t < TP ? p.y_p + (size_t)t * 1024 : p.y_s + (size_t)(t - TP) * 1024;
+                float ss = 0.f;
+#pragma unroll
+                for (int j = 0; j < 4; ++j) ss += (v[r][j][0] * v[r][j][0] + v[r][j][1] * v[r][j][1]) + (v[r][j][2] * v[r][j][2] + v[r][j][3] * v[r][j][3]);
+                const float rstd = 1.0f / sqrtf(wave_sum(ss) * (1.0f / 1024.0f) + 1e-6f);
+#pragma unroll
+                for (int j = 0; j < 4; ++j) { const int col = 4 * lane + 256 * j; const f32x4 g = *(const f32x4*)(p.final_g + col); f32x4 y;
+#pragma unroll
+                    for (int e = 0; e < 4; ++e) y[e] = v[r][j][e] * rstd * g[e];
+                    *(f32x4*)(yr + col) = y; }
+            }
+        }
     }
 }
 
@@ -383,6 +404,32 @@
     }
 }
 
+struct EpiUpPerm {
+    static constexpr bool PERM = true, AFTER_DRAIN = false;
+    bf16_t* H;
+    DI void operator()(const pg8::f32x4 (&acc)[2][2][4][2], const pg8::Unit& u, int wr, int wc, int fr, int fq) const {
+        const int row0 = u.pm * 256 + wr * 64 + fr, col0 = u.pn * 256 + wc * 32 + 8 * fq;
+#pragma unroll
+        for (int ai = 0; ai < 2; ++ai)
+#pragma unroll
+            for (int m = 0; m < 4; ++m) { bf16_t* rp = H + (size_t)(row0 + ai * 128 + m * 16) * 4096 + col0;
+#pragma unroll
+                for (int bj = 0; bj < 2; ++bj) { f32x4 a = acc[ai][bj][m][0], b = acc[ai][bj][m][1];
+#pragma unroll
+                    for (int e = 0; e < 4; ++e) { const float x = fmaxf(a[e], 0.f), y = fmaxf(b[e], 0.f); a[e] = x * x; b[e] = y * y; }
+                    u32x4 w; w.x = cvtpk(a[0], a[1]); w.y = cvtpk(a[2], a[3]); w.z = cvtpk(b[0], b[1]); w.w = cvtpk(b[2], b[3]);
+                    *(u32x4*)(rp + bj * 128) = w; } }
+    }
+};
+DI void gemm_up(LAS unsigned char* lds, const bf16_t* A, const bf16_t* Bt, bf16_t* H) {
+    { pg8::Gemm g{A, Bt, TP, 4096, 1024}; pg8::StaticOrder S; S.init(TP, 4096, (int)gridDim.x, (int)blockIdx.x);
+      EpiUpPerm E{H};
+      pg8::gemm_phase<EpiUpPerm, pg8::StaticOrder, true, true>(lds, g, S, E); }
+    __syncthreads();
+    EmitUp f{H};
+    skinny_gemm<EmitUp, 1>(lds, A + (size_t)TP * 1024, Bt, 4096, 1024, f);
+}
+
 template <class F>
 DI void gemm_all(LAS unsigned char* lds, const bf16_t* A, const bf16_t* Bt, int N, int K, const F& f) {
     { pg8::Gemm g{A, Bt, TP, N, K}; pg8::StaticOrder S; S.init(TP, N, (int)gridDim.x, (int)blockIdx.x);
@@ -405,19 +452,49 @@
     __syncthreads();
     if (lane == 63) wt[wave] = inc;
     __syncthreads();
-    float base = 0.f;
-#pragma unroll
-    for (int w = 0; w < 8; ++w) if (w < wave) base += wt[w];
+    float base = 0.f, total = 0.f;
+#pragma unroll
+    for (int w = 0; w < 8; ++w) { if (w < wave) base += wt[w]; total += wt[w]; }
     const float ex = base + inc - tot;
 #pragma unroll
-    for (int i = 0; i < PER; ++i) { const int pos = tid * PER + i; if (pos < ntot) dst[pos] = ex + v[i]; else if (pos < ndst) dst[pos] = 0.f; }
+    for (int i = 0; i < PER; ++i) { const int pos = tid * PER + i; if (pos < ntot) dst[pos] = ex + v[i]; else if (pos < ndst) dst[pos] = total; }
+}
+DI float wave_max(float v) {
+#pragma unroll
+    for (int o = 1; o < 64; o <<= 1) v = fmaxf(v, __shfl_xor(v, o));
+    return v;
+}
+template <bool SAMPLE>
+DI void kn_item(const Params& p, LAS unsigned char* lds, int b, int h) {
+    const int tid = tid_l(), lane = tid & 63, wave = tid >> 6;
+    LAS float* knl = (LAS float*)(lds + 1024);
+    constexpr int NT = SAMPLE ? 65 : 128;
+    for (int tile = wave; tile < NT; tile += 8) {
+        float ss = 0.f;
+        if (!SAMPLE) { const u32x4* kp = (const u32x4*)(p.Kp + (size_t)(b * SEQ + 64 * tile + lane) * 512 + h * 64);
+#pragma unroll
+            for (int i = 0; i < 8; ++i) { const u32x4 w = kp[i];
+#pragma unroll
+                for (int e = 0; e < 4; ++e) { const float lo = __uint_as_float(w[e] << 16), hi = __uint_as_float(w[e] & 0xffff0000u); ss += lo * lo + hi * hi; } }
+        } else { const float* kp = nullptr;
+            if (tile < 64) kp = p.cfk + ((size_t)(b * PAST + 64 * tile + lane) * 8 + h) * 64; else if (lane < 16) kp = p.fk_s + ((size_t)(b * 16 + lane) * 8 + h) * 64;
+            if (kp) {
+#pragma unroll
+                for (int i = 0; i < 16; ++i) { const f32x4 w = *(const f32x4*)(kp + 4 * i); ss += (w[0] * w[0] + w[1] * w[1]) + (w[2] * w[2] + w[3] * w[3]); } }
+        }
+        const float n = wave_max(sqrtf(ss));
+        if (lane == 0) knl[tile] = n;
+    }
+    __syncthreads();
+    if (tid < NT) { float m = 0.f; for (int i = 0; i <= tid; ++i) m = fmaxf(m, knl[i]); (SAMPLE ? p.KNs + (b * 8 + h) * 80 : p.KNp + (b * 8 + h) * 128)[tid] = m; }
+    __syncthreads();
 }
 DI void phase3(const Params& p, LAS unsigned char* lds) {
     const int tid = tid_l();
     for (int it = blockIdx.x; it < 144; it += gridDim.x) {
-        if (it < 16) { scan_item<16>(lds, p.fl_p + (size_t)(it >> 3) * SEQ * 8 + (it & 7), SEQ, nullptr, SEQ, 8, p.Fp + (size_t)it * SEQ, SEQ); }
+        if (it < 16) { scan_item<16>(lds, p.fl_p + (size_t)(it >> 3) * SEQ * 8 + (it & 7), SEQ, nullptr, SEQ, 8, p.Fp + (size_t)it * SEQ, SEQ); kn_item<false>(p, lds, it >> 3, it & 7); }
         else { const int bh = it - 16, b = bh >> 3, h = bh & 7;
-            scan_item<9>(lds, p.cfl + (size_t)b * PAST * 8 + h, PAST, p.fl_s + (size_t)b * 16 * 8 + h, PAST + 16, 8, p.Fs + (size_t)bh * LPAD, LPAD); }
+            scan_item<9>(lds, p.cfl + (size_t)b * PAST * 8 + h, PAST, p.fl_s + (size_t)b * 16 * 8 + h, PAST + 16, 8, p.Fs + (size_t)bh * LPAD, LPAD); kn_item<true>(p, lds, b, h); }
     }
     for (int i = blockIdx.x * NTHR + tid; i < TT * 128; i += gridDim.x * NTHR) {
         const int t = i >> 7, c = (i & 127) * 4, g = c >> 7, w = 2 << g;
@@ -438,7 +515,7 @@
 }
 
 constexpr int AKS = 9216;
-constexpr int ABUF = 2 * AKS + 256;
+constexpr int ABUF = 2 * AKS + 272;
 #define MFMA32(a, b, c) __builtin_amdgcn_mfma_f32_32x32x16_bf16((a), (b), (c), 0, 0, 0)
 DI float max3f(float a, float b, float c) { float r; asm("v_max3_f32 %0, %1, %2, %3" : "=v"(r) : "v"(a), "v"(b), "v"(c)); return r; }
 DI bf16x8 pack8(const f32x16& s, int base) { u32x4 w; w.x = cvtpk(s[base], s[base + 1]); w.y = cvtpk(s[base + 2], s[base + 3]); w.z = cvtpk(s[base + 4], s[base + 5]); w.w = cvtpk(s[base + 6], s[base + 7]); return __builtin_bit_cast(bf16x8, w); }
@@ -540,7 +617,8 @@
         pv_tile(v, c0, c1, o0, o1);
     }
 }
-DI void sb_post(LAS unsigned char* lds, int t, int wave, int lane, float R) { if (lane == 0) *(LAS unsigned*)(lds + LDS_RING + 64 + (t & 1) * 32 + wave * 4) = (__builtin_amdgcn_ballot_w64(R != 0.f) != 0ull) ? 1u : 0u; }
+DI void sb_post(LAS unsigned char* lds, int t, int wave, int lane, bool notdone) { const bool any = __builtin_amdgcn_ballot_w64(notdone) != 0ull; if (lane == 0) *(LAS unsigned*)(lds + LDS_RING + 64 + (t & 1) * 32 + wave * 4) = any ? 1u : 0u; }
+DI bool fox_notdone(float qn, float kn, float bmax, float m_run) { return qn * kn * 1.01f + bmax + 1.0f > m_run - 126.0f; }
 DI bool sb_all_done(LAS unsigned char* lds, int t) { const LAS u32x4* fp = (const LAS u32x4*)(lds + LDS_RING + 64 + (t & 1) * 32); const u32x4 a = fp[0], b = fp[1];
     return __builtin_amdgcn_readfirstlane((a.x | a.y | a.z | a.w) | (b.x | b.y | b.z | b.w)) == 0u; }
 
@@ -562,6 +640,14 @@
       for (int s = 0; s < 4; ++s) qf[s] = *(const bf16x8*)(qp + 16 * s); }
     const float* Fh = p.Fp + (size_t)(b * 8 + (MODE == 0 ? head : 0)) * SEQ;
     float fref = 0.f; if (MODE == 0) fref = Fh[256 * qb];
+    const float* KNh = p.KNp + (b * 8 + (MODE == 0 ? head : 0)) * 128;
+    float qn = 0.f;
+    if (MODE == 0) {
+#pragma unroll
+        for (int s_ = 0; s_ < 4; ++s_)
+#pragma unroll
+            for (int j = 0; j < 8; ++j) { const float x = __uint_as_float(((unsigned)(unsigned short)qf[s_][j]) << 16); qn += x * x; }
+        qn += __shfl_xor(qn, 32); qn = sqrtf(qn); }
     f32x16 o0, o1;
 #pragma unroll
     for (int i = 0; i < 16; ++i) { o0[i] = 0.f; o1[i] = 0.f; }
@@ -570,9 +656,9 @@
     const bf16_t* kg = p.Kp + (size_t)(b * SEQ + row) * PITCH + head * 64 + ch * 8;
     const bf16_t* vg = p.Vp + (size_t)(b * SEQ + row) * PITCH + head * 64 + ch * 8;
 #define PL_LOAD(JT, KR, VR, FR) do { const int jt_ = (JT); KR = *(const u32x4*)(kg + (size_t)jt_ * 64 * PITCH); VR = *(const u32x4*)(vg + (size_t)jt_ * 64 * PITCH); \
-        if (MODE == 0 && tid < 64) FR = (fref - Fh[64 * jt_ + tid]) * LOG2E; } while (0)
+        if (MODE == 0 && tid < 65) FR = tid < 64 ? (fref - Fh[64 * jt_ + tid]) * LOG2E : KNh[jt_]; } while (0)
 #define PL_STORE(JT, KR, VR, FR) do { const unsigned bo_ = (unsigned)(((JT) % 3) * ABUF); *(LAS u32x4*)(lds + bo_ + row * 144 + ch * 16) = KR; *(LAS u32x4*)(lds + bo_ + AKS + row * 144 + ch * 16) = VR; \
-        if (MODE == 0 && tid < 64) *(LAS float*)(lds + bo_ + 2 * AKS + tid * 4) = FR; } while (0)
+        if (MODE == 0 && tid < 65) *(LAS float*)(lds + bo_ + 2 * AKS + tid * 4) = FR; } while (0)
 #define PL_STAGE(T, KR, VR, FR) do { if ((T) >= 2) PL_STORE((T) - 2, KR, VR, FR); if ((T) >= 4) PL_LOAD((T) - 4, KR, VR, FR); } while (0)
     const unsigned ldsb = (unsigned)(uintptr_t)lds;
     const unsigned krow = 32 * ((l31 >> 2) & 1) + 4 * (l31 >> 3) + (l31 & 3);
@@ -590,9 +676,10 @@
     bool done = false;
 #define PL_ITER(T, DG, KR, VR, FR, C0, C1, N0, N1) do { PL_STAGE(T, KR, VR, FR); \
         prompt_iter<MODE, DG>(lds, ldsb, (T), jt_w, qpos, hh, qf, kofs, fofs, vofs, C0, C1, N0, N1, o0, o1, m_run, l_run, R); \
-        if (MODE == 1) sb_post(lds, (T), wave, lane, R); \
+        if (MODE == 1) sb_post(lds, (T), wave, lane, R != 0.f); \
+        else { const unsigned bo_ = (unsigned)(((T) % 3) * ABUF + 2 * AKS); sb_post(lds, (T), wave, lane, fox_notdone(qn, *(const LAS float*)(lds + bo_ + 256), *(const LAS float*)(lds + bo_ + 252), m_run)); } \
         __syncthreads(); \
-        if (MODE == 1) done = sb_all_done(lds, (T)); } while (0)
+        done = sb_all_done(lds, (T)); } while (0)
     for (int t = top; t >= 4 * qb && !done; t -= 2) {
         PL_ITER(t, true, kA, vA, fA, sa0, sa1, sb0, sb1);
         if (done) break;
@@ -628,6 +715,14 @@
       for (int s = 0; s < 4; ++s) qf[s] = *(const bf16x8*)(qp + 16 * s); }
     const float* Fl = p.Fs + (size_t)(b * 8 + (MODE == 0 ? 4 * ub + (tid >> 6) : 0)) * LPAD;
     float fref = 0.f; if (MODE == 0 && tid < 256) fref = Fl[PAST];
+    const float* KNl = p.KNs + (b * 8 + (MODE == 0 ? 4 * ub + (tid & 3) : 0)) * 80;
+    float qn = 0.f;
+    if (MODE == 0) {
+#pragma unroll
+        for (int s_ = 0; s_ < 4; ++s_)
+#pragma unroll
+            for (int j = 0; j < 8; ++j) { const float x = __uint_as_float(((unsigned)(unsigned short)qf[s_][j]) << 16); qn += x * x; }
+        qn += __shfl_xor(qn, 32); qn = sqrtf(qn); }
     f32x16 o0, o1;
 #pragma unroll
     for (int i = 0; i < 16; ++i) { o0[i] = 0.f; o1[i] = 0.f; }
@@ -640,13 +735,13 @@
             else if (row < 16) { const size_t off = ((size_t)(b * 16 + row) * H + hd) * 64 + 8 * ch; \
                 kr[i][0] = *(const f32x4*)(nK + off); kr[i][1] = *(const f32x4*)(nK + off + 4); vr[i][0] = *(const f32x4*)(nV + off); vr[i][1] = *(const f32x4*)(nV + off + 4); } \
             else { kr[i][0] = (f32x4){0.f, 0.f, 0.f, 0.f}; kr[i][1] = kr[i][0]; vr[i][0] = kr[i][0]; vr[i][1] = kr[i][0]; } } \
-        if (MODE == 0 && tid < 256) freg = (fref - Fl[64 * jt_ + (tid & 63)]) * LOG2E; } while (0)
+        if (MODE == 0 && tid < 260) freg = tid < 256 ? (fref - Fl[64 * jt_ + (tid & 63)]) * LOG2E : KNl[jt_]; } while (0)
 #define SL_STORE() do { \
         _Pragma("unroll") for (int i = 0; i < 4; ++i) { u32x4 kk, vv; \
             kk.x = cvtpk(kr[i][0][0], kr[i][0][1]); kk.y = cvtpk(kr[i][0][2], kr[i][0][3]); kk.z = cvtpk(kr[i][1][0], kr[i][1][1]); kk.w = cvtpk(kr[i][1][2], kr[i][1][3]); \
             vv.x = cvtpk(vr[i][0][0], vr[i][0][1]); vv.y = cvtpk(vr[i][0][2], vr[i][0][3]); vv.z = cvtpk(vr[i][1][0], vr[i][1][1]); vv.w = cvtpk(vr[i][1][2], vr[i][1][3]); \
             *(LAS u32x4*)(lds + i * AKS + row * 144 + ch * 16) = kk; *(LAS u32x4*)(lds + SBUF + i * AKS + row * 144 + ch * 16) = vv; } \
-        if (MODE == 0 && tid < 256) *(LAS float*)(lds + 2 * SBUF + tid * 4) = freg; } while (0)
+        if (MODE == 0 && tid < 260) *(LAS float*)(lds + 2 * SBUF + tid * 4) = freg; } while (0)
     const unsigned ldsb = (unsigned)(uintptr_t)lds;
     const unsigned krow = 32 * ((l31 >> 2) & 1) + 4 * (l31 >> 3) + (l31 & 3);
     const unsigned kofs = slot * AKS + krow * 144 + hh * 16, fofs = 2 * SBUF + slot * 256 + hh * 128;
@@ -655,7 +750,7 @@
     if (!active) R = 0.f;
     for (int t = 64; t >= 0; --t) {
         __syncthreads();
-        if (MODE == 1 && t < 64 && sb_all_done(lds, t + 1)) break;
+        if (t < 64 && sb_all_done(lds, t + 1)) break;
         SL_STORE();
         __syncthreads();
         if (t > 0) SL_LOAD(t - 1);
@@ -664,7 +759,8 @@
             s_tile<MODE>(lds, kofs, fofs, qf, s0, s1);
             tile_compute<MODE>(va, s0, s1, o0, o1, m_run, l_run, R, t == 64, 64 * t + 32 * hh, qpos, hh);
         }
-        if (MODE == 1) sb_post(lds, t, wave, lane, R);
+        if (MODE == 1) sb_post(lds, t, wave, lane, R != 0.f);
+        else sb_post(lds, t, wave, lane, active && fox_notdone(qn, *(const LAS float*)(lds + 2 * SBUF + 1024 + slot * 4), *(const LAS float*)(lds + 2 * SBUF + slot * 256 + 252), m_run));
     }
 #undef SL_LOAD
 #undef SL_STORE
@@ -776,14 +872,14 @@
     { LOADP(p); attn_phase<0, 8>(p, lds, p.ctl); } GSYNC();
     { LOADP(p); EmitRes e{p.x_prompt, p.x_sample, p.mod + 2048, p.X}; gemm_all(lds, p.CAT, p.Woab, 1024, 1024, e); } GSYNC();
     { LOADP(p); norm_phase<false>(p, 0, 1, p.X, p.X + (size_t)TP * 1024); } GSYNC();
-    { LOADP(p); EmitUp e{p.H}; gemm_all(lds, p.XN, p.Wup, 4096, 1024, e); } GSYNC();
+    { LOADP(p); gemm_up(lds, p.XN, p.Wup, p.H); } GSYNC();
     { LOADP(p); EmitRes e{p.X, p.X + (size_t)TP * 1024, p.mod + 5120, p.X}; gemm_all(lds, p.H, p.Wdn, 1024, 4096, e); } GSYNC();
     { LOADP(p); norm_phase<false>(p, 1, 0, p.X, p.X + (size_t)TP * 1024); } GSYNC();
     { LOADP(p); EmitQkvSB e{p.Q, p.Kp, p.Vp, p.sk_p, p.sv_p, p.sk_s, p.sv_s}; gemm_all(lds, p.XN, p.Wsb, 3072, 1024, e); } GSYNC();
     { LOADP(p); attn_phase<1, 16>(p, lds, p.ctl + 64); } GSYNC();
     { LOADP(p); EmitRes e{p.X, p.X + (size_t)TP * 1024, p.mod + (size_t)NSEQ * 6144 + 2048, p.X}; gemm_all(lds, p.CAT, p.Wosb, 1024, 1024, e); } GSYNC();
     { LOADP(p); norm_phase<false>(p, 1, 1, p.X, p.X + (size_t)TP * 1024); } GSYNC();
-    { LOADP(p); EmitUp e{p.H}; gemm_all(lds, p.XN, p.Wup + (size_t)4096 * 1024, 4096, 1024, e); } GSYNC();
+    { LOADP(p); gemm_up(lds, p.XN, p.Wup + (size_t)4096 * 1024, p.H); } GSYNC();
     { LOADP(p); EmitRes e{p.X, p.X + (size_t)TP * 1024, p.mod + (size_t)NSEQ * 6144 + 5120, p.X}; gemm_all(lds, p.H, p.Wdn + (size_t)1024 * 4096, 1024, 4096, e); } GSYNC();
     { LOADP(p); final_norm_phase(p); }
 #endif
@@ -811,7 +907,7 @@
     p.y_p = o; p.y_s = o + 16777216; p.fk_p = o + 17039360; p.fv_p = o + 25427968; p.fl_p = o + 33816576; p.pool_p = o + 33947648; p.sk_p = o + 33963008; p.sv_p = o + 50740224;
     p.fk_s = o + 67517440; p.fv_s = o + 67648512; p.fl_s = o + 67779584; p.pool_s = o + 67781632; p.sk_s = o + 67904512; p.sv_s = o + 68166656;
     unsigned char* ws = (unsigned char*)d_ws; const size_t MB = (size_t)1 << 20;
-    p.ctl = (unsigned*)ws; p.mod = (float*)(ws + 1 * MB); p.Wf = (float*)(ws + 2 * MB); p.Fp = (float*)(ws + 3 * MB); p.Fs = (float*)(ws + 4 * MB);
+    p.ctl = (unsigned*)ws; p.mod = (float*)(ws + 1 * MB); p.Wf = (float*)(ws + 2 * MB); p.Fp = (float*)(ws + 3 * MB); p.Fs = (float*)(ws + 4 * MB); p.KNp = (float*)(ws + 7 * MB); p.KNs = (float*)(ws + 7 * MB + 65536);
     p.Wab = (bf16_t*)(ws + 8 * MB); p.Woab = (bf16_t*)(ws + 12 * MB); p.Wsb = (bf16_t*)(ws + 14 * MB); p.Wosb = (bf16_t*)(ws + 20 * MB); p.Wup = (bf16_t*)(ws + 22 * MB); p.Wdn = (bf16_t*)(ws + 38 * MB);
     p.XN = (bf16_t*)(ws + 54 * MB); p.X = (float*)(ws + 87 * MB); p.Q = (bf16_t*)(ws + 152 * MB); p.Kp = (bf16_t*)(ws + 185 * MB); p.Vp = (bf16_t*)(ws + 217 * MB);
     p.U = (float*)(ws + 249 * MB); p.CAT = (bf16_t*)(ws + 282 * MB); p.H = (bf16_t*)(ws + 315 * MB);
```

Result: no change. 1.628 ms (-1.7%).
